# Performance work log

Hardware: AMD Instinct MI355X
Metric: run time of the kernel (lower is better)

## Reference

```python
"""Hybrid autoregressive decoder trunk: DEPTH layers of
  x = x + 1/2 * SwiGLU_1(RMSNorm(x))                         (macaron half-step before mixing)
  u = RMSNorm(x); z = u @ W_in   (columns partitioned among pooling, GLA, SSM and the 3 branch gates)
  y_pool = causal multi-scale pooling mixer (4 channel groups, trailing windows 2/4/8/16)
  y_gla  = chunked gated linear attention (4 heads, low-rank forget gate, output gate)
  y_ssm  = S5-style complex-diagonal SSM (groups of 16 channels, 64 complex states each) + GLU
  x = x + (sum_b sigmoid(gate_b(u)) * (y_b @ W_br[b])) @ W_out
  x = x + 1/2 * SwiGLU_2(RMSNorm(x))                         (macaron half-step after mixing)
followed by one final RMSNorm.
Input x: (BATCH, SEQ, D_MODEL) float32; output: (BATCH, SEQ, D_MODEL).
"""
import jax
import jax.numpy as jnp
from jax import lax
import numpy as np

D_MODEL = 2048
BATCH = 4
SEQ = 4096
DEPTH = 2

D_FF = ((8 * D_MODEL // 3 + 255) // 256) * 256
EPS = 1e-6
POOL_WIDTH = D_MODEL // 4
POOL_WINDOWS = (2, 4, 8, 16)
POOL_GROUP = POOL_WIDTH // len(POOL_WINDOWS)
GLA_HEADS = 4
GLA_WIDTH = D_MODEL // 2
GLA_DK = GLA_WIDTH // 2 // GLA_HEADS
GLA_DV = GLA_WIDTH // GLA_HEADS
GLA_GATE_RANK = 16
GLA_TAU = 16.0
GLA_CHUNK = 64
SSM_WIDTH = D_MODEL // 4
SSM_GROUP = 16
SSM_GROUPS = SSM_WIDTH // SSM_GROUP
SSM_STATE = 64
DT_MIN = 1e-3
DT_MAX = 1e-1
N_BRANCH = 3
MIX_WIDTH = POOL_WIDTH + GLA_WIDTH + SSM_WIDTH
IN_SIZES = (POOL_WIDTH, GLA_HEADS * GLA_DK, GLA_HEADS * GLA_DK, GLA_WIDTH, GLA_WIDTH,
            GLA_GATE_RANK, SSM_WIDTH, N_BRANCH * D_MODEL)
IN_WIDTH = sum(IN_SIZES)


def rms_norm(x, g):
    xf = x.astype(jnp.float32)
    y = xf * lax.rsqrt(jnp.mean(xf * xf, axis=-1, keepdims=True) + EPS)
    return (y * g.astype(jnp.float32)).astype(x.dtype)


def swiglu(x, w_gate, w_up, w_down):
    return (jax.nn.silu(x @ w_gate) * (x @ w_up)) @ w_down


def split_columns(z):
    idx = np.cumsum(IN_SIZES)[:-1].tolist()
    return jnp.split(z, idx, axis=-1)


def pool_mixer(x, w_group, scale):
    """x: (B,S,POOL_WIDTH). Per group: trailing mean over window w (cumulative-sum form,
    count excludes positions before the sequence start) minus the token, then a per-group
    linear map and a per-channel scale."""
    B, S, _ = x.shape
    xf = x.astype(jnp.float32).reshape(B, S, len(POOL_WINDOWS), POOL_GROUP)
    csum = jnp.cumsum(xf, axis=1)
    pos = jnp.arange(1, S + 1, dtype=jnp.float32)
    means = []
    for i, w in enumerate(POOL_WINDOWS):
        c = csum[:, :, i]
        lagged = jnp.pad(c, ((0, 0), (w, 0), (0, 0)))[:, :S]
        means.append((c - lagged) / jnp.minimum(pos, float(w))[:, None])
    mean = jnp.stack(means, axis=2)
    mixed = jnp.einsum('bsgc,gcd->bsgd', mean - xf, w_group.astype(jnp.float32))
    return (mixed.reshape(B, S, POOL_WIDTH) * scale.astype(jnp.float32)).astype(x.dtype)


def gla_mixer(q, k, v, r, gate_lr, w_gate2, gate_bias, norm_gain):
    """Chunked gated linear attention. q,k: (B,S,H*dk); v,r: (B,S,H*dv); gate_lr: (B,S,rank).
    S_t = diag(alpha_t) S_{t-1} + k_t^T v_t, o_t = q_t S_t, alpha_t = sigmoid(.)^(1/tau)."""
    B, S, _ = q.shape
    H, C = GLA_HEADS, GLA_CHUNK
    N = S // C
    f32 = jnp.float32
    log_a = jax.nn.log_sigmoid((gate_lr @ w_gate2 + gate_bias).astype(f32)) / GLA_TAU

    def chunks(t, d):
        return t.reshape(B, N, C, H, d).transpose(0, 3, 1, 2, 4)

    qc = chunks(q.astype(f32), GLA_DK) * (GLA_DK ** -0.5)
    kc = chunks(k.astype(f32), GLA_DK)
    vc = chunks(v.astype(f32), GLA_DV)
    bc = jnp.cumsum(chunks(log_a, GLA_DK), axis=3)
    b_last = bc[:, :, :, C - 1:C, :]
    b_mid = bc[:, :, :, C // 2 - 1:C // 2, :]
    causal = jnp.tril(jnp.ones((C, C), dtype=bool))
    scores = jnp.einsum('bhnid,bhnjd->bhnij', qc * jnp.exp(bc - b_mid), kc * jnp.exp(b_mid - bc))
    scores = jnp.where(causal, scores, 0.0)
    o_intra = jnp.einsum('bhnij,bhnjv->bhniv', scores, vc)
    q_dec = qc * jnp.exp(bc)
    kv = jnp.einsum('bhncd,bhncv->nbhdv', kc * jnp.exp(b_last - bc), vc)
    chunk_decay = jnp.exp(b_last[:, :, :, 0, :]).transpose(2, 0, 1, 3)

    def step(state, inp):
        dec, kv_n = inp
        return dec[..., None] * state + kv_n, state

    _, states = lax.scan(step, jnp.zeros((B, H, GLA_DK, GLA_DV), f32), (chunk_decay, kv))
    o_inter = jnp.einsum('bhncd,nbhdv->bhncv', q_dec, states)
    o = (o_intra + o_inter).transpose(0, 2, 3, 1, 4).reshape(B, S, H, GLA_DV)
    o = o * lax.rsqrt(jnp.mean(o * o, axis=-1, keepdims=True) + EPS)
    o = o.reshape(B, S, GLA_WIDTH) * norm_gain.astype(f32)
    return (o * jax.nn.silu(r.astype(f32))).astype(q.dtype)


def s5_mixer(x, a_re, a_im, log_dt, b_re, b_im, c_re, c_im, d, w_glu):
    """x: (B,S,SSM_WIDTH). Each group of 16 channels drives one 64-dim complex-diagonal state
    (MIMO). ZOH: A_bar = exp(dt*A), B_bar = (A_bar - 1)/A * B. y = Re(C h) + D x, then GLU."""
    B, S, _ = x.shape
    f32 = jnp.float32
    a_re, a_im = a_re.astype(f32), a_im.astype(f32)
    b_re, b_im = b_re.astype(f32), b_im.astype(f32)
    xf = x.astype(f32)
    xg = xf.reshape(B, S, SSM_GROUPS, SSM_GROUP)
    dt = jnp.exp(log_dt.astype(f32))[:, None]
    mag = jnp.exp(dt * a_re)
    ab_re = mag * jnp.cos(dt * a_im)
    ab_im = mag * jnp.sin(dt * a_im)
    den = a_re * a_re + a_im * a_im
    f_re = ((ab_re - 1.0) * a_re + ab_im * a_im) / den
    f_im = (ab_im * a_re - (ab_re - 1.0) * a_im) / den
    bb_re = f_re[..., None] * b_re - f_im[..., None] * b_im
    bb_im = f_re[..., None] * b_im + f_im[..., None] * b_re
    u_re = jnp.einsum('bsgh,gph->bsgp', xg, bb_re)
    u_im = jnp.einsum('bsgh,gph->bsgp', xg, bb_im)

    def combine(e1, e2):
        a1r, a1i, h1r, h1i = e1
        a2r, a2i, h2r, h2i = e2
        return (a2r * a1r - a2i * a1i, a2r * a1i + a2i * a1r,
                a2r * h1r - a2i * h1i + h2r, a2r * h1i + a2i * h1r + h2i)

    def scan_one(ur, ui):
        ar = jnp.broadcast_to(ab_re, ur.shape)
        ai = jnp.broadcast_to(ab_im, ur.shape)
        _, _, hr, hi = lax.associative_scan(combine, (ar, ai, ur, ui), axis=0)
        return hr, hi

    h_re, h_im = jax.vmap(scan_one)(u_re, u_im)
    y = (jnp.einsum('bsgp,ghp->bsgh', h_re, c_re.astype(f32))
         - jnp.einsum('bsgp,ghp->bsgh', h_im, c_im.astype(f32)))
    y = y.reshape(B, S, SSM_WIDTH) + d.astype(f32) * xf
    y = jax.nn.gelu(y)
    y = y * jax.nn.sigmoid(y @ w_glu.astype(f32))
    return y.astype(x.dtype)


def _normal(key, shape, std):
    return jax.random.normal(key, shape, jnp.float32) * std


def setup_inputs(seed: int = 0) -> dict:
    key = jax.random.key(seed)
    k = jax.random.split(key, 32)
    L, D, F = DEPTH, D_MODEL, D_FF
    G, P, HG = SSM_GROUPS, SSM_STATE, SSM_GROUP
    nq = len(POOL_WINDOWS)
    a_im = jnp.pi * jnp.arange(P, dtype=jnp.float32)
    return {
        'x': _normal(k[0], (BATCH, SEQ, D), 1.0),
        'ffn1_norm': 1.0 + _normal(k[1], (L, D), 0.02),
        'ffn1_w_gate': _normal(k[2], (L, D, F), D ** -0.5),
        'ffn1_w_up': _normal(k[3], (L, D, F), D ** -0.5),
        'ffn1_w_down': _normal(k[4], (L, F, D), F ** -0.5),
        'mix_norm': 1.0 + _normal(k[5], (L, D), 0.02),
        'w_in': _normal(k[6], (L, D, IN_WIDTH), D ** -0.5),
        'pool_w': _normal(k[7], (L, nq, POOL_GROUP, POOL_GROUP), POOL_GROUP ** -0.5),
        'pool_scale': 1.0 + _normal(k[8], (L, POOL_WIDTH), 0.1),
        'gla_w_gate2': _normal(k[9], (L, GLA_GATE_RANK, GLA_HEADS * GLA_DK), GLA_GATE_RANK ** -0.5),
        'gla_gate_bias': _normal(k[10], (L, GLA_HEADS * GLA_DK), 0.01),
        'gla_norm': 1.0 + _normal(k[11], (L, GLA_WIDTH), 0.02),
        'ssm_a_re': -0.5 + _normal(k[12], (L, G, P), 0.01),
        'ssm_a_im': a_im + _normal(k[13], (L, G, P), 0.01),
        'ssm_log_dt': jax.random.uniform(k[14], (L, G), jnp.float32,
                                         float(np.log(DT_MIN)), float(np.log(DT_MAX))),
        'ssm_b_re': _normal(k[15], (L, G, P, HG), (2 * HG) ** -0.5),
        'ssm_b_im': _normal(k[16], (L, G, P, HG), (2 * HG) ** -0.5),
        'ssm_c_re': _normal(k[17], (L, G, HG, P), (2 * P) ** -0.5),
        'ssm_c_im': _normal(k[18], (L, G, HG, P), (2 * P) ** -0.5),
        'ssm_d': _normal(k[19], (L, SSM_WIDTH), 1.0),
        'ssm_w_glu': _normal(k[20], (L, SSM_WIDTH, SSM_WIDTH), SSM_WIDTH ** -0.5),
        'w_branch': _normal(k[21], (L, MIX_WIDTH, D), (MIX_WIDTH // 2) ** -0.5),
        'w_out': _normal(k[22], (L, D, D), D ** -0.5),
        'ffn2_norm': 1.0 + _normal(k[23], (L, D), 0.02),
        'ffn2_w_gate': _normal(k[24], (L, D, F), D ** -0.5),
        'ffn2_w_up': _normal(k[25], (L, D, F), D ** -0.5),
        'ffn2_w_down': _normal(k[26], (L, F, D), F ** -0.5),
        'final_norm': 1.0 + _normal(k[27], (D,), 0.02),
    }


def reference(x, ffn1_norm, ffn1_w_gate, ffn1_w_up, ffn1_w_down, mix_norm, w_in,
              pool_w, pool_scale, gla_w_gate2, gla_gate_bias, gla_norm,
              ssm_a_re, ssm_a_im, ssm_log_dt, ssm_b_re, ssm_b_im, ssm_c_re, ssm_c_im,
              ssm_d, ssm_w_glu, w_branch, w_out,
              ffn2_norm, ffn2_w_gate, ffn2_w_up, ffn2_w_down, final_norm):
    B, S, D = x.shape
    p0, p1 = POOL_WIDTH, POOL_WIDTH + GLA_WIDTH
    for l in range(DEPTH):
        x = x + 0.5 * swiglu(rms_norm(x, ffn1_norm[l]), ffn1_w_gate[l], ffn1_w_up[l], ffn1_w_down[l])
        u = rms_norm(x, mix_norm[l])
        z = u @ w_in[l]
        p_in, q, k, v, r, g_lr, s_in, gate_logits = split_columns(z)
        y_pool = pool_mixer(p_in, pool_w[l], pool_scale[l])
        y_gla = gla_mixer(q, k, v, r, g_lr, gla_w_gate2[l], gla_gate_bias[l], gla_norm[l])
        y_ssm = s5_mixer(s_in, ssm_a_re[l], ssm_a_im[l], ssm_log_dt[l], ssm_b_re[l], ssm_b_im[l],
                         ssm_c_re[l], ssm_c_im[l], ssm_d[l], ssm_w_glu[l])
        gates = jax.nn.sigmoid(gate_logits.astype(jnp.float32)).astype(x.dtype).reshape(B, S, N_BRANCH, D)
        wb = w_branch[l]
        merged = (gates[:, :, 0] * (y_pool @ wb[:p0])
                  + gates[:, :, 1] * (y_gla @ wb[p0:p1])
                  + gates[:, :, 2] * (y_ssm @ wb[p1:]))
        x = x + merged @ w_out[l]
        x = x + 0.5 * swiglu(rms_norm(x, ffn2_norm[l]), ffn2_w_gate[l], ffn2_w_up[l], ffn2_w_down[l])
    return rms_norm(x, final_norm)
```

## Files before the change

### kernel.hip

```cpp
#include <hip/hip_runtime.h>
#include <hip/hip_cooperative_groups.h>
#include <cstdio>
#include <cstdint>
namespace cg = cooperative_groups;

#ifndef MK_MULTI_LAUNCH
#define MK_MULTI_LAUNCH 0
#endif

#define LAS __attribute__((address_space(3)))
typedef unsigned short bf16_t;
typedef short bf16x8 __attribute__((ext_vector_type(8)));
typedef float f32x4 __attribute__((ext_vector_type(4)));
typedef unsigned u32x4 __attribute__((ext_vector_type(4)));
typedef unsigned u32x2 __attribute__((ext_vector_type(2)));

constexpr int T = 16384, DM = 2048, FF = 5632, SEQ = 4096;
constexpr int ZW = 10240;
constexpr int ZC_POOL = 0, ZC_Q = 512, ZC_K = 1024, ZC_V = 1536, ZC_R = 2560, ZC_S = 3584, ZC_G = 4096;
constexpr int YC_GLA = 512, YC_SSM = 1536;
constexpr int INW = 10256;
constexpr float EPS = 1e-6f;

constexpr size_t MiB = 1u << 20;
constexpr size_t WS_RSS = 0;
constexpr size_t WS_BAR = 917504;
constexpr size_t WS_WGT = 1 * MiB;
constexpr size_t WS_L64 = 1 * MiB + 131072;
constexpr size_t WS_GLR = 2 * MiB;
constexpr size_t WS_DEC = 3 * MiB;
constexpr size_t WS_KT = 4 * MiB;
constexpr size_t WS_E = 5 * MiB;
constexpr size_t WS_HC = 9 * MiB;
constexpr size_t WS_MET = 11 * MiB;
constexpr size_t WS_MCT = 19 * MiB;
constexpr size_t WS_YS = 27 * MiB;
constexpr size_t WS_W1U = 43 * MiB, WS_W1D = 87 * MiB, WS_WIN = 109 * MiB, WS_WBR = 149 * MiB, WS_WO = 157 * MiB, WS_WGLU = 165 * MiB;
constexpr size_t WS_W2U = 166 * MiB, WS_W2D = 210 * MiB;
constexpr size_t WS_XB = 232 * MiB, WS_Y = 296 * MiB, WS_MB = 360 * MiB, WS_KV = 424 * MiB, WS_Z = 488 * MiB, WS_END = 808 * MiB;

constexpr int LDS_BYTES = 147456;

__device__ __forceinline__ unsigned f2bf(float f) { unsigned u = __float_as_uint(f); return (u + 0x7fffu + ((u >> 16) & 1u)) >> 16; }
__device__ __forceinline__ float bf2f(unsigned short b) { return __uint_as_float(((unsigned)b) << 16); }
__device__ __forceinline__ unsigned pk2(float lo, float hi) { return f2bf(lo) | (f2bf(hi) << 16); }
__device__ __forceinline__ float bflo(unsigned w) { return __uint_as_float(w << 16); }
__device__ __forceinline__ float bfhi(unsigned w) { return __uint_as_float(w & 0xffff0000u); }
__device__ __forceinline__ float wave_sum(float v) {
#pragma unroll
    for (int o = 1; o < 64; o <<= 1) v += __shfl_xor(v, o);
    return v;
}
__device__ __forceinline__ float sigmoid_f(float x) { return __builtin_amdgcn_rcpf(1.f + __expf(-x)); }
__device__ __forceinline__ float gelu_tanh_f(float x) {
    const float u = 0.7978845608028654f * (x + 0.044715f * x * x * x);
    const float t = 1.f - 2.f * __builtin_amdgcn_rcpf(1.f + __expf(2.f * u));
    return 0.5f * x * (1.f + t);
}
#define LDS_WAIT() asm volatile("s_waitcnt lgkmcnt(0)" ::: "memory")
__device__ __forceinline__ int otid() { int t = threadIdx.x; asm volatile("" : "+v"(t)); return t; }
__device__ __forceinline__ f32x4 mfma16(bf16x8 a, bf16x8 b, f32x4 c) { return __builtin_amdgcn_mfma_f32_16x16x32_bf16(a, b, c, 0, 0, 0); }

namespace pg8 {
constexpr int BM = 256, BK = 64, HALF = 128, HTB = HALF * BK * 2, STAGE_BYTES = 8 * HTB, NXCD = 8, WGM = 8;
__host__ __device__ __forceinline__ int lds_byte(int r, int c) { const int st = (r >> 4) * 2 + (c >> 5), rr = r & 15, cc = c & 31, ob = rr * 64 + cc * 2; return st * 1024 + (ob ^ (((ob >> 9) & 1) << 5)); }
__host__ __device__ __forceinline__ void stage_rc(int b, int& R, int& C) { const int st = b / 1024, sb = b % 1024, swz = sb ^ (((sb >> 9) & 1) << 5); R = (st >> 1) * 16 + swz / 64; C = (st & 1) * 32 + (swz % 64) / 2; }
__host__ __device__ __forceinline__ int perm32(int rho) { const int n = rho >> 4, i = rho & 15; return 8 * (i >> 2) + 4 * n + (i & 3); }

struct Unit { int pm, pn; };
struct Gemm { const bf16_t* A; const bf16_t* Bt; int M, N, K, lda, ldb; };

struct StaticOrder {
    int nM, nN, nwg, G, c;
    __device__ void init(int M, int N, int G_, int c_) { nM = M / BM; nN = N / BM; nwg = nM * nN; G = G_; c = c_; }
    __device__ bool next(int i, Unit& u) const {
        const long L = (long)i * G + c; if (L >= nwg) return false;
        int wgid = (int)L; { const int q = nwg / NXCD, r = nwg % NXCD, xcd = wgid % NXCD, off = wgid / NXCD; wgid = (xcd < r ? xcd * (q + 1) : r * (q + 1) + (xcd - r) * q) + off; }
        const int nig = WGM * nN, gid = wgid / nig, fm = gid * WGM, gsz = (nM - fm) < WGM ? (nM - fm) : WGM;
        u.pm = fm + ((wgid % nig) % gsz); u.pn = (wgid % nig) / gsz; return true;
    }
};

template <class Epi>
__device__ __forceinline__ void gemm_phase(LAS unsigned char* lds, const Gemm g, const StaticOrder& S, const Epi& E) {
    const int tid = otid(), wid = __builtin_amdgcn_readfirstlane(tid >> 6), lane = tid & 63, wr = wid >> 2, wc = wid & 3, fr = lane & 15, fq = lane >> 4;
    const int nt = g.K / BK;
    unsigned voffA[2], voffB[2];
#pragma unroll
    for (int i = 0; i < 2; ++i) { int R, C; stage_rc(tid * 16 + i * 8192, R, C); const int Rb = (R & ~31) + perm32(R & 31);
        voffA[i] = (unsigned)(R * g.lda + C) * 2u; voffB[i] = (unsigned)(Rb * g.ldb + C) * 2u; }
    const size_t kstep = (size_t)(BK * 2);
    const size_t hstepA = (size_t)HALF * g.lda * 2, hstepB = (size_t)HALF * g.ldb * 2;
    const size_t tstepA = 2 * hstepA, tstepB = 2 * hstepB;
    const unsigned ldsw = (unsigned)wid * 1024u;
    const int aoff = lds_byte(wr * 64 + fr, fq * 8), boff = lds_byte(wc * 32 + fr, fq * 8);
#define PG8_SA(b, h) (((b) * 2 + (h)) * HTB)
#define PG8_SB(b, h) ((4 + (b) * 2 + (h)) * HTB)
#define PG8_STAGE(bufoff, gbase, voff) do { _Pragma("unroll") for (int _i = 0; _i < 2; ++_i) \
        __builtin_amdgcn_global_load_lds((const unsigned*)((const char*)(gbase) + (voff)[_i]), (LAS unsigned*)(lds + (bufoff) + ldsw + _i * 8192), 16, 0, 0); } while (0)
#define PG8_LDA(dst, b, h) do { _Pragma("unroll") for (int m = 0; m < 4; ++m) _Pragma("unroll") for (int k = 0; k < 2; ++k) dst[m][k] = *(const LAS bf16x8*)(lds + PG8_SA(b, h) + aoff + m * 2048 + k * 1024); } while (0)
#define PG8_LDB(dst, b, h) do { _Pragma("unroll") for (int n = 0; n < 2; ++n) _Pragma("unroll") for (int k = 0; k < 2; ++k) dst[n][k] = *(const LAS bf16x8*)(lds + PG8_SB(b, h) + boff + n * 2048 + k * 1024); } while (0)
#define PG8_MMA(ai, bj, At, Bt) do { __builtin_amdgcn_s_setprio(1); _Pragma("unroll") for (int m = 0; m < 4; ++m) _Pragma("unroll") for (int n = 0; n < 2; ++n) _Pragma("unroll") for (int k = 0; k < 2; ++k) \
        acc[ai][bj][m][n] = __builtin_amdgcn_mfma_f32_16x16x32_bf16(Bt[n][k], At[m][k], acc[ai][bj][m][n], 0, 0, 0); __builtin_amdgcn_s_setprio(0); } while (0)
#define PG8_WAIT_V(n) asm volatile("s_waitcnt vmcnt(" #n ")" ::: "memory")
#define PG8_WAIT_L(n) asm volatile("s_waitcnt lgkmcnt(" #n ")" ::: "memory")
#define PG8_BAR __builtin_amdgcn_s_barrier()
#define PG8_SCHED __builtin_amdgcn_sched_barrier(0)
    Unit cur, nxt; int ui = 0;
    if (!S.next(0, cur)) return;
    f32x4 acc[2][2][4][2];
#pragma unroll
    for (int a = 0; a < 2; ++a)
#pragma unroll
        for (int b = 0; b < 2; ++b)
#pragma unroll
            for (int m = 0; m < 4; ++m)
#pragma unroll
                for (int n = 0; n < 2; ++n) acc[a][b][m][n] = (f32x4){0.f, 0.f, 0.f, 0.f};
    bf16x8 At[4][2], B0[2][2], B1[2][2];
    const char* cA = (const char*)g.A + (size_t)cur.pm * tstepA; const char* cB = (const char*)g.Bt + (size_t)cur.pn * tstepB;
    PG8_STAGE(PG8_SB(0, 0), cB, voffB); PG8_STAGE(PG8_SB(0, 1), cB + hstepB, voffB); PG8_STAGE(PG8_SA(0, 0), cA, voffA); PG8_STAGE(PG8_SA(0, 1), cA + hstepA, voffA);
    if (wr == 1) PG8_BAR;
    PG8_WAIT_V(2); PG8_BAR;
    PG8_STAGE(PG8_SB(1, 0), cB + kstep, voffB); PG8_STAGE(PG8_SA(1, 0), cA + kstep, voffA); PG8_STAGE(PG8_SB(1, 1), cB + hstepB + kstep, voffB);
    PG8_WAIT_V(6); PG8_BAR;
    for (;;) {
        const bool has_next = S.next(ui + 1, nxt);
        const char* nA = has_next ? (const char*)g.A + (size_t)nxt.pm * tstepA : cA; const char* nB = has_next ? (const char*)g.Bt + (size_t)nxt.pn * tstepB : cB;
        for (int t = 0; t < nt; t += 2) {
            const bool last = (t == nt - 2);
            const char* a1 = cA + (size_t)(t + 1) * kstep;
            const char* a2 = last ? nA : cA + (size_t)(t + 2) * kstep; const char* b2 = last ? nB : cB + (size_t)(t + 2) * kstep;
            const char* a3 = a2 + kstep; const char* b3 = b2 + kstep;
            PG8_LDB(B0, 0, 0); PG8_LDB(B1, 0, 1); PG8_SCHED; PG8_LDA(At, 0, 0); PG8_STAGE(PG8_SA(1, 1), a1 + hstepA, voffA);
            PG8_WAIT_V(8); PG8_WAIT_L(0); PG8_BAR; PG8_MMA(0, 0, At, B0); PG8_MMA(0, 1, At, B1); PG8_BAR; PG8_SCHED;
            PG8_LDA(At, 0, 1); PG8_STAGE(PG8_SB(0, 0), b2, voffB); PG8_STAGE(PG8_SB(0, 1), b2 + hstepB, voffB); PG8_STAGE(PG8_SA(0, 0), a2, voffA);
            PG8_WAIT_V(8); PG8_WAIT_L(0); PG8_BAR; PG8_MMA(1, 0, At, B0); PG8_MMA(1, 1, At, B1); PG8_BAR; PG8_SCHED;
            PG8_LDB(B0, 1, 0); PG8_LDB(B1, 1, 1); PG8_SCHED; PG8_LDA(At, 1, 0); PG8_STAGE(PG8_SA(0, 1), a2 + hstepA, voffA);
            PG8_WAIT_V(8); PG8_WAIT_L(0); PG8_BAR; PG8_MMA(0, 0, At, B0); PG8_MMA(0, 1, At, B1); PG8_BAR; PG8_SCHED;
            PG8_LDA(At, 1, 1); PG8_STAGE(PG8_SB(1, 0), b3, voffB); PG8_STAGE(PG8_SB(1, 1), b3 + hstepB, voffB); PG8_STAGE(PG8_SA(1, 0), a3, voffA);
            PG8_WAIT_V(8); PG8_WAIT_L(0); PG8_BAR; PG8_MMA(1, 0, At, B0); PG8_MMA(1, 1, At, B1); PG8_BAR; PG8_SCHED;
        }
        if (wr == 0) PG8_BAR;
        E(acc, cur, wr, wc, fr, fq);
        if (!has_next) break;
#pragma unroll
        for (int a = 0; a < 2; ++a)
#pragma unroll
            for (int b = 0; b < 2; ++b)
#pragma unroll
                for (int m = 0; m < 4; ++m)
#pragma unroll
                    for (int n = 0; n < 2; ++n) acc[a][b][m][n] = (f32x4){0.f, 0.f, 0.f, 0.f};
        cur = nxt; cA = nA; cB = nB; ++ui;
        if (wr == 1) PG8_BAR;
    }
    PG8_WAIT_V(0);
    PG8_BAR;
#undef PG8_SA
#undef PG8_SB
#undef PG8_STAGE
#undef PG8_LDA
#undef PG8_LDB
#undef PG8_MMA
#undef PG8_WAIT_V
#undef PG8_WAIT_L
#undef PG8_BAR
#undef PG8_SCHED
}

typedef const f32x4 (&AccRef)[2][2][4][2];

struct EpiFfnUp {
    bf16_t* H; const unsigned long long* rss;
    __device__ __forceinline__ void operator()(AccRef acc, const Unit& u, int wr, int wc, int fr, int fq) const {
        const int row0 = u.pm * BM + wr * 64 + fr, col0 = u.pn * 128 + wc * 32 + 8 * fq;
#pragma unroll
        for (int ai = 0; ai < 2; ++ai)
#pragma unroll
            for (int m = 0; m < 4; ++m) {
                const int row = row0 + ai * HALF + m * 16;
                const float rinv = rsqrtf((float)rss[row] * (1.f / (16777216.f * DM)) + EPS);
                float h[8];
#pragma unroll
                for (int n = 0; n < 2; ++n)
#pragma unroll
                    for (int j = 0; j < 4; ++j) { const float gg = acc[ai][0][m][n][j] * rinv, uu = acc[ai][1][m][n][j] * rinv; h[n * 4 + j] = gg * uu * sigmoid_f(gg); }
                u32x4 o; o.x = pk2(h[0], h[1]); o.y = pk2(h[2], h[3]); o.z = pk2(h[4], h[5]); o.w = pk2(h[6], h[7]);
                *(u32x4*)(H + (size_t)row * FF + col0) = o;
            }
    }
};
struct EpiWin {
    bf16_t* Z; const unsigned long long* rss;
    __device__ __forceinline__ void operator()(AccRef acc, const Unit& u, int wr, int wc, int fr, int fq) const {
        const int row0 = u.pm * BM + wr * 64 + fr, col0 = u.pn * BM + wc * 32 + 8 * fq;
        const bool sg = u.pn >= 16;
#pragma unroll
        for (int ai = 0; ai < 2; ++ai)
#pragma unroll
            for (int m = 0; m < 4; ++m) {
                const int row = row0 + ai * HALF + m * 16;
                const float rinv = rsqrtf((float)rss[row] * (1.f / (16777216.f * DM)) + EPS);
#pragma unroll
                for (int bj = 0; bj < 2; ++bj) {
                    float h[8];
#pragma unroll
                    for (int n = 0; n < 2; ++n)
#pragma unroll
                        for (int j = 0; j < 4; ++j) { const float v = acc[ai][bj][m][n][j] * rinv; h[n * 4 + j] = sg ? sigmoid_f(v) : v; }
                    u32x4 o; o.x = pk2(h[0], h[1]); o.y = pk2(h[2], h[3]); o.z = pk2(h[4], h[5]); o.w = pk2(h[6], h[7]);
                    *(u32x4*)(Z + (size_t)row * ZW + col0 + bj * HALF) = o;
                }
            }
    }
};
struct EpiResid {
    const float* xin; float* xout; bf16_t* XB; unsigned long long* rssn; float scale;
    __device__ __forceinline__ void operator()(AccRef acc, const Unit& u, int wr, int wc, int fr, int fq) const {
        const int row0 = u.pm * BM + wr * 64 + fr, col0 = u.pn * BM + wc * 32 + 8 * fq;
#pragma unroll
        for (int ai = 0; ai < 2; ++ai)
#pragma unroll
            for (int m = 0; m < 4; ++m) {
                const int row = row0 + ai * HALF + m * 16;
                float ss = 0.f;
#pragma unroll
                for (int bj = 0; bj < 2; ++bj) {
                    const size_t off = (size_t)row * DM + col0 + bj * HALF;
                    f32x4 x0 = *(const f32x4*)(xin + off), x1 = *(const f32x4*)(xin + off + 4);
                    x0 = x0 + acc[ai][bj][m][0] * scale; x1 = x1 + acc[ai][bj][m][1] * scale;
                    *(f32x4*)(xout + off) = x0; *(f32x4*)(xout + off + 4) = x1;
                    u32x4 o; o.x = pk2(x0[0], x0[1]); o.y = pk2(x0[2], x0[3]); o.z = pk2(x1[0], x1[1]); o.w = pk2(x1[2], x1[3]);
                    *(u32x4*)(XB + off) = o;
                    ss += x0[0] * x0[0] + x0[1] * x0[1] + x0[2] * x0[2] + x0[3] * x0[3] + x1[0] * x1[0] + x1[1] * x1[1] + x1[2] * x1[2] + x1[3] * x1[3];
                }
                ss += __shfl_xor(ss, 16); ss += __shfl_xor(ss, 32);
                if (fq == 0) atomicAdd(rssn + row, (unsigned long long)(ss * 16777216.f));
            }
    }
};
struct EpiBranch {
    const bf16_t* G; bf16_t* MB; int accum;
    __device__ __forceinline__ void operator()(AccRef acc, const Unit& u, int wr, int wc, int fr, int fq) const {
        const int row0 = u.pm * BM + wr * 64 + fr, col0 = u.pn * BM + wc * 32 + 8 * fq;
#pragma unroll
        for (int ai = 0; ai < 2; ++ai)
#pragma unroll
            for (int m = 0; m < 4; ++m) {
                const int row = row0 + ai * HALF + m * 16;
#pragma unroll
                for (int bj = 0; bj < 2; ++bj) {
                    const int col = col0 + bj * HALF;
                    const u32x4 gv = *(const u32x4*)(G + (size_t)row * ZW + col);
                    u32x4 pv = (u32x4){0u, 0u, 0u, 0u};
                    if (accum) pv = *(const u32x4*)(MB + (size_t)row * DM + col);
                    const f32x4 a0 = acc[ai][bj][m][0], a1 = acc[ai][bj][m][1];
                    u32x4 o;
                    o.x = pk2(bflo(pv.x) + bflo(gv.x) * a0[0], bfhi(pv.x) + bfhi(gv.x) * a0[1]);
                    o.y = pk2(bflo(pv.y) + bflo(gv.y) * a0[2], bfhi(pv.y) + bfhi(gv.y) * a0[3]);
                    o.z = pk2(bflo(pv.z) + bflo(gv.z) * a1[0], bfhi(pv.z) + bfhi(gv.z) * a1[1]);
                    o.w = pk2(bflo(pv.w) + bflo(gv.w) * a1[2], bfhi(pv.w) + bfhi(gv.w) * a1[3]);
                    *(u32x4*)(MB + (size_t)row * DM + col) = o;
                }
            }
    }
};
struct EpiGlu {
    const bf16_t* YS; bf16_t* Y;
    __device__ __forceinline__ void operator()(AccRef acc, const Unit& u, int wr, int wc, int fr, int fq) const {
        const int row0 = u.pm * BM + wr * 64 + fr, col0 = u.pn * BM + wc * 32 + 8 * fq;
#pragma unroll
        for (int ai = 0; ai < 2; ++ai)
#pragma unroll
            for (int m = 0; m < 4; ++m) {
                const int row = row0 + ai * HALF + m * 16;
#pragma unroll
                for (int bj = 0; bj < 2; ++bj) {
                    const int col = col0 + bj * HALF;
                    const u32x4 yv = *(const u32x4*)(YS + (size_t)row * 512 + col);
                    const f32x4 a0 = acc[ai][bj][m][0], a1 = acc[ai][bj][m][1];
                    u32x4 o;
                    o.x = pk2(bflo(yv.x) * sigmoid_f(a0[0]), bfhi(yv.x) * sigmoid_f(a0[1]));
                    o.y = pk2(bflo(yv.y) * sigmoid_f(a0[2]), bfhi(yv.y) * sigmoid_f(a0[3]));
                    o.z = pk2(bflo(yv.z) * sigmoid_f(a1[0]), bfhi(yv.z) * sigmoid_f(a1[1]));
                    o.w = pk2(bflo(yv.w) * sigmoid_f(a1[2]), bfhi(yv.w) * sigmoid_f(a1[3]));
                    *(u32x4*)(Y + (size_t)row * DM + YC_SSM + col) = o;
                }
            }
    }
};
}

struct Args { const float* in[28]; float* out; unsigned char* ws; int ph_lo, ph_hi; };
enum { I_X = 0, I_F1N, I_F1G, I_F1U, I_F1D, I_MIXN, I_WIN, I_POOLW, I_POOLS, I_GW2, I_GB, I_GNORM, I_ARE, I_AIM, I_LDT, I_BRE, I_BIM, I_CRE, I_CIM,
       I_SD, I_WGLU, I_WBR, I_WOUT, I_F2N, I_F2G, I_F2U, I_F2D, I_FINN };

__device__ __forceinline__ void tr_item(const float* W, int ldw, int col0, const float* ksc, bf16_t* WT, int ldt, int drow, int k0, int n0, float* scr, int lane) {
#pragma unroll 8
    for (int i = 0; i < 32; ++i) { const int kk = 2 * i + (lane >> 5); float v = W[(size_t)(k0 + kk) * ldw + col0 + n0 + (lane & 31)]; if (ksc) v *= ksc[k0 + kk]; scr[kk * 33 + (lane & 31)] = v; }
    LDS_WAIT();
    const int c = lane & 7;
#pragma unroll
    for (int j = 0; j < 4; ++j) { const int n = (lane >> 3) + 8 * j; const float* s = scr + (8 * c) * 33 + n;
        u32x4 o; o.x = pk2(s[0 * 33], s[1 * 33]); o.y = pk2(s[2 * 33], s[3 * 33]); o.z = pk2(s[4 * 33], s[5 * 33]); o.w = pk2(s[6 * 33], s[7 * 33]);
        *(u32x4*)(WT + (size_t)(drow + n) * ldt + k0 + 8 * c) = o; }
    LDS_WAIT();
}
__device__ __forceinline__ bool tr_try(int& r, const float* W, int ldw, int K, int N, int col0, const float* ksc, bf16_t* WT, int ldt, int drow0, int mode, float* scr, int lane) {
    const int nblk = N / 32, items = (K / 64) * nblk;
    if (r >= items) { r -= items; return false; }
    const int kb = r / nblk, n0 = (r % nblk) * 32;
    const int drow = drow0 + (mode ? ((n0 >> 7) * 256 + (n0 & 127)) : n0);
    tr_item(W, ldw, col0, ksc, WT, ldt, drow, kb * 64, n0, scr, lane);
    return true;
}

__device__ __forceinline__ void cpow_d(double th, double la, int j, double& pr, double& pi) {
    const double y = th * (double)j;
    const double kq = __builtin_rint(y * 0.63661977236758134308);
    double r = __builtin_fma(-kq, 1.57079632679489655800, y); r = __builtin_fma(-kq, 6.12323399573676603587e-17, r);
    const double r2 = r * r;
    double s = 1.0 - r2 / 272.0; s = 1.0 - r2 / 210.0 * s; s = 1.0 - r2 / 156.0 * s; s = 1.0 - r2 / 110.0 * s; s = 1.0 - r2 / 72.0 * s; s = 1.0 - r2 / 42.0 * s; s = 1.0 - r2 / 20.0 * s; s = 1.0 - r2 / 6.0 * s; s *= r;
    double c = 1.0 - r2 / 240.0; c = 1.0 - r2 / 182.0 * c; c = 1.0 - r2 / 132.0 * c; c = 1.0 - r2 / 90.0 * c; c = 1.0 - r2 / 56.0 * c; c = 1.0 - r2 / 30.0 * c; c = 1.0 - r2 / 12.0 * c; c = 1.0 - r2 / 2.0 * c;
    const int q = ((int)kq) & 3;
    double sn = s, cs = c;
    if (q == 1) { sn = c; cs = -s; } else if (q == 2) { sn = -s; cs = -c; } else if (q == 3) { sn = -c; cs = s; }
    const double x = la * (double)j * (1.0 / 64.0);
    double e = 1.0 + x / 10.0; e = 1.0 + x / 9.0 * e; e = 1.0 + x / 8.0 * e; e = 1.0 + x / 7.0 * e; e = 1.0 + x / 6.0 * e; e = 1.0 + x / 5.0 * e; e = 1.0 + x / 4.0 * e; e = 1.0 + x / 3.0 * e; e = 1.0 + x / 2.0 * e; e = 1.0 + x * e;
#pragma unroll
    for (int i = 0; i < 6; ++i) e = e * e;
    pr = e * cs; pi = e * sn;
}

__device__ __forceinline__ void phase_prep(const Args& a, int l, unsigned char* lds, int G) {
    const int tid = otid(), lane = tid & 63, wave = tid >> 6;
    unsigned char* ws = a.ws;
    const int gw = blockIdx.x * 8 + wave, NGW = G * 8;
    float* scr = (float*)(lds + wave * 16384);
    const float* f1n = a.in[I_F1N] + (size_t)l * DM; const float* f2n = a.in[I_F2N] + (size_t)l * DM; const float* mxn = a.in[I_MIXN] + (size_t)l * DM;
    const float* f1g = a.in[I_F1G] + (size_t)l * DM * FF; const float* f1u = a.in[I_F1U] + (size_t)l * DM * FF; const float* f1d = a.in[I_F1D] + (size_t)l * FF * DM;
    const float* f2g = a.in[I_F2G] + (size_t)l * DM * FF; const float* f2u = a.in[I_F2U] + (size_t)l * DM * FF; const float* f2d = a.in[I_F2D] + (size_t)l * FF * DM;
    const float* win = a.in[I_WIN] + (size_t)l * DM * INW; const float* wbr = a.in[I_WBR] + (size_t)l * DM * DM; const float* wout = a.in[I_WOUT] + (size_t)l * DM * DM;
    const float* wglu = a.in[I_WGLU] + (size_t)l * 512 * 512;
    constexpr int IT_FU = (DM / 64) * (FF / 32), IT_FD = (FF / 64) * (DM / 32), IT_WA = (DM / 64) * (3584 / 32), IT_WB = (DM / 64) * (6656 / 32),
                  IT_BR = (1536 / 64) * (DM / 32), IT_WO = (DM / 64) * (DM / 32), IT_GL = (512 / 64) * (512 / 32);
    constexpr int IT_TOTAL = 4 * IT_FU + 2 * IT_FD + IT_WA + IT_WB + IT_BR + IT_WO + IT_GL;
    for (int it = gw; it < IT_TOTAL; it += NGW) {
        int r = it;
        if (tr_try(r, f1g, FF, DM, FF, 0, f1n, (bf16_t*)(ws + WS_W1U), DM, 0, 1, scr, lane)) continue;
        if (tr_try(r, f1u, FF, DM, FF, 0, f1n, (bf16_t*)(ws + WS_W1U), DM, 128, 1, scr, lane)) continue;
        if (tr_try(r, f2g, FF, DM, FF, 0, f2n, (bf16_t*)(ws + WS_W2U), DM, 0, 1, scr, lane)) continue;
        if (tr_try(r, f2u, FF, DM, FF, 0, f2n, (bf16_t*)(ws + WS_W2U), DM, 128, 1, scr, lane)) continue;
        if (tr_try(r, f1d, DM, FF, DM, 0, nullptr, (bf16_t*)(ws + WS_W1D), FF, 0, 0, scr, lane)) continue;
        if (tr_try(r, f2d, DM, FF, DM, 0, nullptr, (bf16_t*)(ws + WS_W2D), FF, 0, 0, scr, lane)) continue;
        if (tr_try(r, win, INW, DM, 3584, 0, mxn, (bf16_t*)(ws + WS_WIN), DM, 0, 0, scr, lane)) continue;
        if (tr_try(r, win, INW, DM, 6656, 3600, mxn, (bf16_t*)(ws + WS_WIN), DM, 3584, 0, scr, lane)) continue;
        if (tr_try(r, wbr + (size_t)512 * DM, DM, 1536, DM, 0, nullptr, (bf16_t*)(ws + WS_WBR) + 512, DM, 0, 0, scr, lane)) continue;
        if (tr_try(r, wout, DM, DM, DM, 0, nullptr, (bf16_t*)(ws + WS_WO), DM, 0, 0, scr, lane)) continue;
        tr_try(r, wglu, 512, 512, 512, 0, nullptr, (bf16_t*)(ws + WS_WGLU), 512, 0, 0, scr, lane);
    }
    {
        const float* pw = a.in[I_POOLW] + (size_t)l * 4 * 128 * 128; const float* ps = a.in[I_POOLS] + (size_t)l * 512;
        bf16_t* WbT = (bf16_t*)(ws + WS_WBR);
        for (int n = blockIdx.x; n < DM; n += G) {
            const int k = tid, g = k >> 7;
            const float* pr = pw + (size_t)k * 128;
            float s = 0.f;
#pragma unroll 8
            for (int d = 0; d < 128; ++d) s += pr[d] * ps[g * 128 + d] * wbr[(size_t)(g * 128 + d) * DM + n];
            WbT[(size_t)n * DM + k] = (bf16_t)f2bf(s);
        }
    }
    {
        bf16_t* WGT = (bf16_t*)(ws + WS_WGT);
        for (int i = blockIdx.x * 512 + tid; i < 16 * DM; i += G * 512) { const int j = i >> 11, k = i & 2047; WGT[i] = (bf16_t)f2bf(mxn[k] * win[(size_t)k * INW + 3584 + j]); }
    }
    {
        const float* are = a.in[I_ARE] + (size_t)l * 32 * 64; const float* aim = a.in[I_AIM] + (size_t)l * 32 * 64; const float* ldt = a.in[I_LDT] + (size_t)l * 32;
        const float* bre = a.in[I_BRE] + (size_t)l * 32 * 64 * 16; const float* bim = a.in[I_BIM] + (size_t)l * 32 * 64 * 16;
        const float* cre = a.in[I_CRE] + (size_t)l * 32 * 16 * 64; const float* cim = a.in[I_CIM] + (size_t)l * 32 * 16 * 64;
        const float* sd = a.in[I_SD] + (size_t)l * 512;
        bf16_t* KT = (bf16_t*)(ws + WS_KT); bf16_t* MET = (bf16_t*)(ws + WS_MET); bf16_t* MCT = (bf16_t*)(ws + WS_MCT); float* L64 = (float*)(ws + WS_L64);
        float* s_pw = (float*)lds;
        float* s_f = s_pw + 128;
        float* s_bbr = s_f + 128;
        float* s_bbi = s_bbr + 1024;
        __syncthreads();
        for (int it = blockIdx.x; it < 32 * 65; it += G) {
            const int g = it / 65, j = it % 65;
            if (tid < 64) {
                const int p = tid;
                const double dt = (double)expf(ldt[g]);
                const double ar = (double)are[g * 64 + p], ai = (double)aim[g * 64 + p];
                double pr, pi, l1r, l1i;
                cpow_d(dt * ai, dt * ar, j, pr, pi);
                cpow_d(dt * ai, dt * ar, 1, l1r, l1i);
                const double den = ar * ar + ai * ai;
                const double fr = ((l1r - 1.0) * ar + l1i * ai) / den, fi = (l1i * ar - (l1r - 1.0) * ai) / den;
                s_pw[2 * p] = (float)pr; s_pw[2 * p + 1] = (float)pi; s_f[2 * p] = (float)fr; s_f[2 * p + 1] = (float)fi;
                if (j == 64) { L64[(g * 64 + p) * 2] = (float)pr; L64[(g * 64 + p) * 2 + 1] = (float)pi; }
            }
            __syncthreads();
#pragma unroll
            for (int i = 0; i < 2; ++i) { const int idx = tid + i * 512, p = idx >> 4; const float fr = s_f[2 * p], fi = s_f[2 * p + 1];
                const float br = bre[(size_t)g * 1024 + idx], bi = bim[(size_t)g * 1024 + idx];
                s_bbr[idx] = fr * br - fi * bi; s_bbi[idx] = fr * bi + fi * br; }
            __syncthreads();
            if (j < 64) {
                if (tid < 256) {
                    const int h = tid >> 4, hp = tid & 15; float s = 0.f;
                    for (int p = 0; p < 64; ++p) { const float cr = cre[(size_t)(g * 16 + h) * 64 + p], ci = cim[(size_t)(g * 16 + h) * 64 + p], pr = s_pw[2 * p], pi = s_pw[2 * p + 1];
                        const float wr = cr * pr - ci * pi, wi = cr * pi + ci * pr; s += wr * s_bbr[p * 16 + hp] - wi * s_bbi[p * 16 + hp]; }
                    if (j == 0 && h == hp) s += sd[g * 16 + h];
                    KT[((size_t)(g * 64 + j) * 16 + h) * 16 + hp] = (bf16_t)f2bf(s);
                }
#pragma unroll
                for (int i = 0; i < 2; ++i) { const int idx = tid + i * 512, p = idx >> 4, hp = idx & 15; const float pr = s_pw[2 * p], pi = s_pw[2 * p + 1], br = s_bbr[idx], bi = s_bbi[idx];
                    const int jp = 63 - j;
                    MET[((size_t)(g * 128 + p) * 64 + jp) * 16 + hp] = (bf16_t)f2bf(pr * br - pi * bi);
                    MET[((size_t)(g * 128 + 64 + p) * 64 + jp) * 16 + hp] = (bf16_t)f2bf(pr * bi + pi * br); }
            }
            if (j >= 1) {
                const int sp = j - 1;
#pragma unroll
                for (int i = 0; i < 2; ++i) { const int idx = tid + i * 512, h = idx >> 6, p = idx & 63; const float cr = cre[(size_t)(g * 16 + h) * 64 + p], ci = cim[(size_t)(g * 16 + h) * 64 + p], pr = s_pw[2 * p], pi = s_pw[2 * p + 1];
                    const size_t base = ((size_t)g * 1024 + sp * 16 + h) * 128;
                    MCT[base + p] = (bf16_t)f2bf(cr * pr - ci * pi); MCT[base + 64 + p] = (bf16_t)f2bf(-(cr * pi + ci * pr)); }
            }
            __syncthreads();
        }
    }
    if (l == 0) {
        const float* x = a.in[I_X]; bf16_t* XB = (bf16_t*)(ws + WS_XB); unsigned long long* rss = (unsigned long long*)(ws + WS_RSS);
        for (int row = gw; row < T; row += NGW) {
            const f32x4* xr = (const f32x4*)(x + (size_t)row * DM) + lane; u32x2* o = (u32x2*)(XB + (size_t)row * DM) + lane;
            float ss = 0.f;
#pragma unroll
            for (int i = 0; i < 8; ++i) { const f32x4 v = xr[64 * i]; ss += v[0] * v[0] + v[1] * v[1] + v[2] * v[2] + v[3] * v[3]; u32x2 w; w.x = pk2(v[0], v[1]); w.y = pk2(v[2], v[3]); o[64 * i] = w; }
            ss = wave_sum(ss);
            if (lane == 0) rss[row] = (unsigned long long)(ss * 16777216.f);
        }
        for (int i = blockIdx.x * 512 + tid; i < 6 * T; i += G * 512) rss[T + i] = 0ull;
    }
}

__device__ __forceinline__ void phase_glr(const Args& a, const unsigned long long* rss, int G) {
    const int tid = otid(), lane = tid & 63, wave = tid >> 6, r16 = lane & 15, quad = lane >> 4;
    const int gw = blockIdx.x * 8 + wave, NGW = G * 8;
    const bf16_t* XB = (const bf16_t*)(a.ws + WS_XB); const bf16_t* WGT = (const bf16_t*)(a.ws + WS_WGT); float* GLR = (float*)(a.ws + WS_GLR);
    for (int task = gw; task < T / 16; task += NGW) {
        const int r0 = task * 16;
        f32x4 acc = (f32x4){0.f, 0.f, 0.f, 0.f};
        const bf16_t* ap = XB + (size_t)(r0 + r16) * DM + quad * 8; const bf16_t* bp = WGT + (size_t)r16 * DM + quad * 8;
#pragma unroll 8
        for (int kb = 0; kb < 64; ++kb) acc = mfma16(*(const bf16x8*)(ap + kb * 32), *(const bf16x8*)(bp + kb * 32), acc);
#pragma unroll
        for (int i = 0; i < 4; ++i) { const int row = r0 + quad * 4 + i; GLR[(size_t)row * 16 + r16] = acc[i] * rsqrtf((float)rss[row] * (1.f / (16777216.f * DM)) + EPS); }
    }
}

__device__ __forceinline__ void phase_pool(const Args& a, int G) {
    const bf16_t* Z = (const bf16_t*)(a.ws + WS_Z); bf16_t* Y = (bf16_t*)(a.ws + WS_Y);
    for (int idx = blockIdx.x * 512 + otid(); idx < T * 64; idx += G * 512) {
        const int t = idx >> 6, c0 = (idx & 63) * 8, w = 2 << (c0 >> 7), s = t & (SEQ - 1);
        const int cnt = (s + 1) < w ? (s + 1) : w;
        float sum[8], x0[8];
#pragma unroll
        for (int i = 0; i < 8; ++i) sum[i] = 0.f;
        for (int j = 0; j < cnt; ++j) {
            const u32x4 v = *(const u32x4*)(Z + (size_t)(t - j) * ZW + ZC_POOL + c0);
            const float f[8] = {bflo(v.x), bfhi(v.x), bflo(v.y), bfhi(v.y), bflo(v.z), bfhi(v.z), bflo(v.w), bfhi(v.w)};
#pragma unroll
            for (int i = 0; i < 8; ++i) { sum[i] += f[i]; if (j == 0) x0[i] = f[i]; }
        }
        const float inv = 1.f / (float)cnt;
        u32x4 o; o.x = pk2(sum[0] * inv - x0[0], sum[1] * inv - x0[1]); o.y = pk2(sum[2] * inv - x0[2], sum[3] * inv - x0[3]);
        o.z = pk2(sum[4] * inv - x0[4], sum[5] * inv - x0[5]); o.w = pk2(sum[6] * inv - x0[6], sum[7] * inv - x0[7]);
        *(u32x4*)(Y + (size_t)t * DM + c0) = o;
    }
}

constexpr int OFF_BC = 0, OFF_QP = 32768, OFF_KP = 50176, OFF_OB = 0, OFF_QD = 67584, OFF_VT = 84992, OFF_PB = 121856, OFF_GL = 131072, OFF_TOT = 135168;
constexpr int PQ = 136, PV = 72, POB = 260;

__device__ __forceinline__ void gla_bc(const Args& a, int l, unsigned char* lds, int t0, int h) {
    const int tid = otid(), d = tid & 127, jq = tid >> 7;
    float* BC = (float*)(lds + OFF_BC); float* GL = (float*)(lds + OFF_GL); float* TOT = (float*)(lds + OFF_TOT);
    const float* GLR = (const float*)(a.ws + WS_GLR);
    const float* w2 = a.in[I_GW2] + (size_t)l * 16 * 512; const float* gb = a.in[I_GB] + (size_t)l * 512;
    for (int i = tid; i < 1024; i += 512) GL[i] = GLR[(size_t)t0 * 16 + i];
    float w[16];
#pragma unroll
    for (int r = 0; r < 16; ++r) w[r] = w2[r * 512 + h * 128 + d];
    const float bias = gb[h * 128 + d];
    __syncthreads();
    float run = 0.f;
#pragma unroll 4
    for (int jj = 0; jj < 16; ++jj) {
        const int j = jq * 16 + jj;
        float z = bias;
#pragma unroll
        for (int r = 0; r < 16; ++r) z += GL[j * 16 + r] * w[r];
        const float la = (fminf(z, 0.f) - __logf(1.f + __expf(-fabsf(z)))) * (1.f / 16.f);
        run += la; BC[j * 128 + d] = run;
    }
    TOT[jq * 128 + d] = run;
    __syncthreads();
    float off = 0.f;
    for (int q = 0; q < jq; ++q) off += TOT[q * 128 + d];
    if (jq > 0) {
#pragma unroll 4
        for (int jj = 0; jj < 16; ++jj) BC[(jq * 16 + jj) * 128 + d] += off;
    }
    __syncthreads();
}

__device__ __forceinline__ void gla_kv_unit(const Args& a, int l, unsigned char* lds, int unit) {
    const int tid = otid(), lane = tid & 63, wave = tid >> 6, r16 = lane & 15, quad = lane >> 4;
    const int bh = unit >> 6, n = unit & 63, b = bh >> 2, h = bh & 3, t0 = b * SEQ + n * 64;
    const bf16_t* Z = (const bf16_t*)(a.ws + WS_Z); bf16_t* KV = (bf16_t*)(a.ws + WS_KV); float* DEC = (float*)(a.ws + WS_DEC);
    gla_bc(a, l, lds, t0, h);
    const float* BC = (const float*)(lds + OFF_BC); bf16_t* KTl = (bf16_t*)(lds + OFF_QP); bf16_t* VT = (bf16_t*)(lds + OFF_VT);
    {
        const int d = tid & 127, jq = tid >> 7; const float bl = BC[63 * 128 + d];
#pragma unroll 4
        for (int jj = 0; jj < 16; ++jj) { const int j = jq * 16 + jj; const float kv = bf2f(Z[(size_t)(t0 + j) * ZW + ZC_K + h * 128 + d]);
            KTl[d * PV + j] = (bf16_t)f2bf(kv * __expf(bl - BC[j * 128 + d])); }
        if (jq == 0) DEC[(size_t)unit * 128 + d] = __expf(bl);
        const int v = tid & 255, jh = tid >> 8;
#pragma unroll 4
        for (int jj = 0; jj < 32; ++jj) { const int j = jh * 32 + jj; VT[v * PV + j] = Z[(size_t)(t0 + j) * ZW + ZC_V + h * 256 + v]; }
    }
    __syncthreads();
    f32x4 acc[8][2];
#pragma unroll
    for (int i = 0; i < 8; ++i) { acc[i][0] = (f32x4){0.f, 0.f, 0.f, 0.f}; acc[i][1] = (f32x4){0.f, 0.f, 0.f, 0.f}; }
#pragma unroll
    for (int kb = 0; kb < 2; ++kb) {
        bf16x8 bf[2];
#pragma unroll
        for (int v2 = 0; v2 < 2; ++v2) bf[v2] = *(const bf16x8*)(VT + ((wave * 2 + v2) * 16 + r16) * PV + kb * 32 + quad * 8);
#pragma unroll
        for (int db = 0; db < 8; ++db) { const bf16x8 af = *(const bf16x8*)(KTl + (db * 16 + r16) * PV + kb * 32 + quad * 8);
            acc[db][0] = mfma16(af, bf[0], acc[db][0]); acc[db][1] = mfma16(af, bf[1], acc[db][1]); }
    }
#pragma unroll
    for (int db = 0; db < 8; ++db)
#pragma unroll
        for (int v2 = 0; v2 < 2; ++v2) { const int v = (wave * 2 + v2) * 16 + r16; u32x2 o; o.x = pk2(acc[db][v2][0], acc[db][v2][1]); o.y = pk2(acc[db][v2][2], acc[db][v2][3]);
            *(u32x2*)(KV + ((size_t)unit * 256 + v) * 128 + db * 16 + quad * 4) = o; }
    __syncthreads();
}

__device__ __forceinline__ void gla_scan(const Args& a, int G) {
    bf16_t* KV = (bf16_t*)(a.ws + WS_KV); const float* DEC = (const float*)(a.ws + WS_DEC);
    for (int id = blockIdx.x * 512 + otid(); id < 16 * 256 * 32; id += G * 512) {
        const int bh = id >> 13, v = (id >> 5) & 255, d0 = (id & 31) * 4;
        float s0 = 0.f, s1 = 0.f, s2 = 0.f, s3 = 0.f;
#pragma unroll 8
        for (int n = 0; n < 64; ++n) {
            const int unit = bh * 64 + n;
            u32x2* p = (u32x2*)(KV + ((size_t)unit * 256 + v) * 128 + d0);
            const u32x2 kv = *p; const f32x4 dc = *(const f32x4*)(DEC + (size_t)unit * 128 + d0);
            u32x2 o; o.x = pk2(s0, s1); o.y = pk2(s2, s3); *p = o;
            s0 = dc[0] * s0 + bflo(kv.x); s1 = dc[1] * s1 + bfhi(kv.x); s2 = dc[2] * s2 + bflo(kv.y); s3 = dc[3] * s3 + bfhi(kv.y);
        }
    }
}

__device__ __forceinline__ void gla_out_unit(const Args& a, int l, unsigned char* lds, int unit) {
    const int tid = otid(), lane = tid & 63, wave = tid >> 6, r16 = lane & 15, quad = lane >> 4;
    const int bh = unit >> 6, n = unit & 63, b = bh >> 2, h = bh & 3, t0 = b * SEQ + n * 64;
    const bf16_t* Z = (const bf16_t*)(a.ws + WS_Z); const bf16_t* KV = (const bf16_t*)(a.ws + WS_KV); bf16_t* Y = (bf16_t*)(a.ws + WS_Y);
    gla_bc(a, l, lds, t0, h);
    const float* BC = (const float*)(lds + OFF_BC);
    bf16_t* QP = (bf16_t*)(lds + OFF_QP); bf16_t* KP = (bf16_t*)(lds + OFF_KP); bf16_t* QD = (bf16_t*)(lds + OFF_QD); bf16_t* VT = (bf16_t*)(lds + OFF_VT); bf16_t* PB = (bf16_t*)(lds + OFF_PB);
    float* OB = (float*)(lds + OFF_OB);
    {
        const int d = tid & 127, jq = tid >> 7; const float bm = BC[31 * 128 + d];
#pragma unroll 4
        for (int jj = 0; jj < 16; ++jj) { const int j = jq * 16 + jj; const float bcv = BC[j * 128 + d];
            const float qv = bf2f(Z[(size_t)(t0 + j) * ZW + ZC_Q + h * 128 + d]) * 0.08838834764831845f, kv = bf2f(Z[(size_t)(t0 + j) * ZW + ZC_K + h * 128 + d]);
            QP[j * PQ + d] = (bf16_t)f2bf(qv * __expf(bcv - bm)); KP[j * PQ + d] = (bf16_t)f2bf(kv * __expf(bm - bcv)); QD[j * PQ + d] = (bf16_t)f2bf(qv * __expf(bcv)); }
        const int v = tid & 255, jh = tid >> 8;
#pragma unroll 4
        for (int jj = 0; jj < 32; ++jj) { const int j = jh * 32 + jj; VT[v * PV + j] = Z[(size_t)(t0 + j) * ZW + ZC_V + h * 256 + v]; }
    }
    __syncthreads();
    {
        const int ib = wave >> 1;
#pragma unroll
        for (int jbi = 0; jbi < 2; ++jbi) {
            const int jb = (wave & 1) * 2 + jbi;
            f32x4 sc = (f32x4){0.f, 0.f, 0.f, 0.f};
            if (jb <= ib) {
#pragma unroll
                for (int kb = 0; kb < 4; ++kb) sc = mfma16(*(const bf16x8*)(QP + (ib * 16 + r16) * PQ + kb * 32 + quad * 8), *(const bf16x8*)(KP + (jb * 16 + r16) * PQ + kb * 32 + quad * 8), sc);
            }
#pragma unroll
            for (int i = 0; i < 4; ++i) { const int row = ib * 16 + quad * 4 + i, col = jb * 16 + r16; PB[row * PV + col] = (bf16_t)f2bf(col <= row ? sc[i] : 0.f); }
        }
    }
    __syncthreads();
    f32x4 acc[4][2];
#pragma unroll
    for (int i = 0; i < 4; ++i) { acc[i][0] = (f32x4){0.f, 0.f, 0.f, 0.f}; acc[i][1] = (f32x4){0.f, 0.f, 0.f, 0.f}; }
#pragma unroll
    for (int kb = 0; kb < 2; ++kb) {
        bf16x8 bf[2];
#pragma unroll
        for (int v2 = 0; v2 < 2; ++v2) bf[v2] = *(const bf16x8*)(VT + ((wave * 2 + v2) * 16 + r16) * PV + kb * 32 + quad * 8);
#pragma unroll
        for (int ib = 0; ib < 4; ++ib) { const bf16x8 af = *(const bf16x8*)(PB + (ib * 16 + r16) * PV + kb * 32 + quad * 8);
            acc[ib][0] = mfma16(af, bf[0], acc[ib][0]); acc[ib][1] = mfma16(af, bf[1], acc[ib][1]); }
    }
#pragma unroll
    for (int kb = 0; kb < 4; ++kb) {
        bf16x8 bf[2];
#pragma unroll
        for (int v2 = 0; v2 < 2; ++v2) bf[v2] = *(const bf16x8*)(KV + ((size_t)unit * 256 + (wave * 2 + v2) * 16 + r16) * 128 + kb * 32 + quad * 8);
#pragma unroll
        for (int ib = 0; ib < 4; ++ib) { const bf16x8 af = *(const bf16x8*)(QD + (ib * 16 + r16) * PQ + kb * 32 + quad * 8);
            acc[ib][0] = mfma16(af, bf[0], acc[ib][0]); acc[ib][1] = mfma16(af, bf[1], acc[ib][1]); }
    }
#pragma unroll
    for (int ib = 0; ib < 4; ++ib)
#pragma unroll
        for (int v2 = 0; v2 < 2; ++v2)
#pragma unroll
            for (int i = 0; i < 4; ++i) OB[(ib * 16 + quad * 4 + i) * POB + (wave * 2 + v2) * 16 + r16] = acc[ib][v2][i];
    __syncthreads();
    {
        const float* gn = a.in[I_GNORM] + (size_t)l * 1024 + h * 256 + lane * 4;
        const f32x4 gain = *(const f32x4*)gn;
#pragma unroll 2
        for (int rr = 0; rr < 8; ++rr) {
            const int i = wave * 8 + rr;
            const f32x4 v = *(const f32x4*)(OB + i * POB + lane * 4);
            const float ss = wave_sum(v[0] * v[0] + v[1] * v[1] + v[2] * v[2] + v[3] * v[3]);
            const float rinv = rsqrtf(ss * (1.f / 256.f) + EPS);
            const u32x2 rv = *(const u32x2*)(Z + (size_t)(t0 + i) * ZW + ZC_R + h * 256 + lane * 4);
            const float r0 = bflo(rv.x), r1 = bfhi(rv.x), r2 = bflo(rv.y), r3 = bfhi(rv.y);
            u32x2 o; o.x = pk2(v[0] * rinv * gain[0] * r0 * sigmoid_f(r0), v[1] * rinv * gain[1] * r1 * sigmoid_f(r1));
            o.y = pk2(v[2] * rinv * gain[2] * r2 * sigmoid_f(r2), v[3] * rinv * gain[3] * r3 * sigmoid_f(r3));
            *(u32x2*)(Y + (size_t)(t0 + i) * DM + YC_GLA + h * 256 + lane * 4) = o;
        }
    }
    __syncthreads();
}

__device__ __forceinline__ void ssm_end_unit(const Args& a, int unit) {
    const int tid = otid(), lane = tid & 63, wave = tid >> 6, r16 = lane & 15, quad = lane >> 4;
    const int g = unit >> 2, rb = unit & 3;
    const bf16_t* Z = (const bf16_t*)(a.ws + WS_Z); const bf16_t* MET = (const bf16_t*)(a.ws + WS_MET); float* E = (float*)(a.ws + WS_E);
    const int crow = rb * 64 + (wave & 3) * 16, qg = (wave >> 2) * 64;
    const int ch = (quad & 1) * 8, jo = quad >> 1;
    f32x4 acc[4];
#pragma unroll
    for (int i = 0; i < 4; ++i) acc[i] = (f32x4){0.f, 0.f, 0.f, 0.f};
    const bf16_t* ap = Z + (size_t)((crow + r16) * 64 + jo) * ZW + ZC_S + g * 16 + ch;
    const bf16_t* bp = MET + ((size_t)(g * 128 + qg + r16) * 64 + jo) * 16 + ch;
#pragma unroll 4
    for (int kb = 0; kb < 32; ++kb) {
        const bf16x8 af = *(const bf16x8*)(ap + (size_t)kb * 2 * ZW);
#pragma unroll
        for (int nb = 0; nb < 4; ++nb) acc[nb] = mfma16(af, *(const bf16x8*)(bp + (size_t)nb * 16 * 1024 + kb * 32), acc[nb]);
    }
#pragma unroll
    for (int nb = 0; nb < 4; ++nb)
#pragma unroll
        for (int i = 0; i < 4; ++i) E[((size_t)(crow + quad * 4 + i) * 32 + g) * 128 + qg + nb * 16 + r16] = acc[nb][i];
}
__device__ __forceinline__ void ssm_scan(const Args& a, int id) {
    const int b = id >> 11, g = (id >> 6) & 31, p = id & 63;
    const float* E = (const float*)(a.ws + WS_E); bf16_t* HC = (bf16_t*)(a.ws + WS_HC); const float* L64 = (const float*)(a.ws + WS_L64);
    const float lr = L64[(g * 64 + p) * 2], li = L64[(g * 64 + p) * 2 + 1];
    float hr = 0.f, hi = 0.f;
#pragma unroll 8
    for (int n = 0; n < 64; ++n) {
        const size_t base = ((size_t)(b * 64 + n) * 32 + g) * 128;
        HC[base + p] = (bf16_t)f2bf(hr); HC[base + 64 + p] = (bf16_t)f2bf(hi);
        const float er = E[base + p], ei = E[base + 64 + p];
        const float nr = lr * hr - li * hi + er, ni = lr * hi + li * hr + ei;
        hr = nr; hi = ni;
    }
}
__device__ __forceinline__ void ssm_out_unit(const Args& a, int unit) {
    const int tid = otid(), lane = tid & 63, wave = tid >> 6, r16 = lane & 15, quad = lane >> 4;
    const int g = unit >> 4, cb = unit & 15;
    const bf16_t* Z = (const bf16_t*)(a.ws + WS_Z); const bf16_t* KT = (const bf16_t*)(a.ws + WS_KT); const bf16_t* MCT = (const bf16_t*)(a.ws + WS_MCT);
    const bf16_t* HC = (const bf16_t*)(a.ws + WS_HC); bf16_t* YS = (bf16_t*)(a.ws + WS_YS);
    const int ch = (quad & 1) * 8, jo = quad >> 1;
    f32x4 acc[2][4];
#pragma unroll
    for (int i = 0; i < 2; ++i)
#pragma unroll
        for (int k = 0; k < 4; ++k) acc[i][k] = (f32x4){0.f, 0.f, 0.f, 0.f};
    const int kbn = cb * 2 + 2;
    for (int kb = 0; kb < kbn; ++kb) {
        const int jp = kb * 2 + jo;
        bf16x8 af[2];
#pragma unroll
        for (int rk = 0; rk < 2; ++rk) af[rk] = *(const bf16x8*)(Z + (size_t)((wave * 32 + rk * 16 + r16) * 64 + jp) * ZW + ZC_S + g * 16 + ch);
#pragma unroll
        for (int nb = 0; nb < 4; ++nb) {
            const int sp = cb * 4 + nb, dl = sp - jp;
            if (kb * 2 > sp) continue;
            bf16x8 bf = (bf16x8){0, 0, 0, 0, 0, 0, 0, 0};
            if (dl >= 0) bf = *(const bf16x8*)(KT + ((size_t)(g * 64 + dl) * 16 + r16) * 16 + ch);
            acc[0][nb] = mfma16(af[0], bf, acc[0][nb]); acc[1][nb] = mfma16(af[1], bf, acc[1][nb]);
        }
    }
#pragma unroll
    for (int kb = 0; kb < 4; ++kb) {
        bf16x8 af[2];
#pragma unroll
        for (int rk = 0; rk < 2; ++rk) af[rk] = *(const bf16x8*)(HC + ((size_t)(wave * 32 + rk * 16 + r16) * 32 + g) * 128 + kb * 32 + quad * 8);
#pragma unroll
        for (int nb = 0; nb < 4; ++nb) { const bf16x8 bf = *(const bf16x8*)(MCT + ((size_t)g * 1024 + (cb * 4 + nb) * 16 + r16) * 128 + kb * 32 + quad * 8);
            acc[0][nb] = mfma16(af[0], bf, acc[0][nb]); acc[1][nb] = mfma16(af[1], bf, acc[1][nb]); }
    }
#pragma unroll
    for (int rk = 0; rk < 2; ++rk)
#pragma unroll
        for (int nb = 0; nb < 4; ++nb)
#pragma unroll
            for (int i = 0; i < 4; ++i) { const int chunk = wave * 32 + rk * 16 + quad * 4 + i, t = chunk * 64 + cb * 4 + nb;
                YS[(size_t)t * 512 + g * 16 + r16] = (bf16_t)f2bf(gelu_tanh_f(acc[rk][nb][i])); }
}

__device__ __forceinline__ void phase_final(const Args& a, int G) {
    const int tid = otid(), lane = tid & 63, wave = tid >> 6;
    const int gw = blockIdx.x * 8 + wave, NGW = G * 8;
    const unsigned long long* rss = (const unsigned long long*)(a.ws + WS_RSS) + (size_t)6 * T; const float* gf = a.in[I_FINN];
    for (int row = gw; row < T; row += NGW) {
        const float rinv = rsqrtf((float)rss[row] * (1.f / (16777216.f * DM)) + EPS);
        f32x4* xr = (f32x4*)(a.out + (size_t)row * DM) + lane; const f32x4* gr = (const f32x4*)gf + lane;
#pragma unroll
        for (int i = 0; i < 8; ++i) { f32x4 v = xr[64 * i]; const f32x4 gg = gr[64 * i]; v = v * rinv * gg; xr[64 * i] = v; }
    }
}


#define XB_TMO      128
#define XB_XCNT(j)  (256  + 64 * (j))
#define XB_XSUB(j)  (1280 + 64 * (j))
#define XB_XGEN(j)  (2304 + 64 * (j))
#define XB_TOP      3328
#define XB_TOPGEN   3392
#define XCD_BAR_WORDS 3456
#define XB_SPIN_CAP (1u << 18)
__device__ __forceinline__ unsigned xb_ld(unsigned* p)              { return __hip_atomic_load(p, __ATOMIC_RELAXED, __HIP_MEMORY_SCOPE_AGENT); }
__device__ __forceinline__ unsigned xb_add(unsigned* p, unsigned v) { return __hip_atomic_fetch_add(p, v, __ATOMIC_RELAXED, __HIP_MEMORY_SCOPE_AGENT); }
__device__ __forceinline__ unsigned xb_xcc_id() { return (unsigned)__builtin_amdgcn_s_getreg((3 << 11) | 20) & 0xFu; }
#define XB_SPIN(cond, bar) do { unsigned _sp = 0; while (cond) { __builtin_amdgcn_s_sleep(1); \
    if ((++_sp & 255u) == 0u) { if (xb_ld(&(bar)[XB_TMO])) break; if (_sp > XB_SPIN_CAP) { atomicAdd(&(bar)[XB_TMO], 1u); break; } } } } while (0)
struct XcdBarrier { unsigned* bar; unsigned x; volatile LAS unsigned* st; };
__device__ __forceinline__ XcdBarrier xcd_barrier_post(unsigned* bar, volatile LAS unsigned* st) {
    XcdBarrier b; b.bar = bar; b.x = xb_xcc_id(); b.st = st;
    if (threadIdx.x == 0) (void)xb_add(&bar[XB_XCNT(b.x)], 1u);
    return b;
}
__device__ __forceinline__ void xcd_barrier_complete(unsigned* bar, unsigned x, unsigned& nloc, unsigned& nx) {
    const unsigned G = gridDim.x * gridDim.y * gridDim.z;
    unsigned sum, cnt, mine, sp = 0u;
    for (;;) {
        sum = 0u; cnt = 0u; mine = 0u;
#pragma unroll
        for (unsigned j = 0; j < 16; ++j) { const unsigned c = xb_ld(&bar[XB_XCNT(j)]); sum += c; cnt += (c > 0u) ? 1u : 0u; mine = (j == x) ? c : mine; }
        if (sum == G) break;
        __builtin_amdgcn_s_sleep(1);
        if ((++sp & 255u) == 0u) { if (xb_ld(&bar[XB_TMO])) break; if (sp > XB_SPIN_CAP) { atomicAdd(&bar[XB_TMO], 1u); break; } }
    }
    nloc = mine > 0u ? mine : 1u; nx = cnt > 0u ? cnt : 1u;
}
__device__ __forceinline__ void xcd_barrier(const XcdBarrier& b) {
    asm volatile("s_waitcnt vmcnt(0)" ::: "memory");
    __syncthreads();
    if (threadIdx.x == 0) {
        unsigned* bar = b.bar;
        __builtin_amdgcn_s_waitcnt(0);
        unsigned nloc = b.st[0], nx = b.st[1];
        if (nloc == 0u) { xcd_barrier_complete(bar, b.x, nloc, nx); b.st[0] = nloc; b.st[1] = nx; }
        const unsigned old = xb_add(&bar[XB_XSUB(b.x)], 1u);
        const unsigned gen = old / nloc;
        if (old + 1u == (gen + 1u) * nloc) {
            __builtin_amdgcn_fence(__ATOMIC_RELEASE, "agent");
            asm volatile("s_waitcnt vmcnt(0)" ::: "memory");
            const unsigned og = xb_add(&bar[XB_TOP], 1u);
            const unsigned tg = og / nx;
            if (og + 1u == (tg + 1u) * nx) xb_add(&bar[XB_TOPGEN], 1u);
            else XB_SPIN(xb_ld(&bar[XB_TOPGEN]) == tg, bar);
            __builtin_amdgcn_fence(__ATOMIC_ACQUIRE, "agent");
            xb_add(&bar[XB_XGEN(b.x)], 1u);
            asm volatile("s_waitcnt vmcnt(0)" ::: "memory");
        } else {
            XB_SPIN(xb_ld(&bar[XB_XGEN(b.x)]) == gen, bar);
            __builtin_amdgcn_fence(__ATOMIC_ACQUIRE, "agent");
            asm volatile("s_waitcnt vmcnt(0)" ::: "memory");
        }
    }
    __syncthreads();
}

constexpr int PH_PER_LAYER = 12, N_PHASES = 2 * PH_PER_LAYER + 1;

__global__ void __launch_bounds__(512, 2) mega_fwd(Args a) {
    extern __shared__ __attribute__((aligned(16))) unsigned char lds[];
    cg::grid_group grid = cg::this_grid();
    const int G = gridDim.x;
    unsigned char* ws = a.ws;
    LAS unsigned char* ldsl = (LAS unsigned char*)lds;
    unsigned long long* rssb = (unsigned long long*)(ws + WS_RSS);
    volatile LAS unsigned* bst = (volatile LAS unsigned*)(ldsl + (LDS_BYTES - 64));
    if (threadIdx.x < 2) bst[threadIdx.x] = 0u;
    __syncthreads();
    XcdBarrier bar = xcd_barrier_post((unsigned*)(ws + WS_BAR), bst);
#if !MK_MULTI_LAUNCH
    if (a.ph_hi - a.ph_lo > 1) grid.sync();
#endif
    for (int ph = a.ph_lo; ph < a.ph_hi; ++ph) {
        if (ph != a.ph_lo) xcd_barrier(bar);
        if (ph == N_PHASES - 1) { phase_final(a, G); continue; }
        const int l = ph / PH_PER_LAYER, k = ph % PH_PER_LAYER;
#ifdef PROBE_K
        for (int rep = 0; rep < ((k == PROBE_K) ? 2 : 1); ++rep) {
        if (rep) xcd_barrier(bar);
#endif
        if (k == 0) {
#ifndef NO_PREP
            phase_prep(a, l, lds, G);
#endif
        } else if (k == 1 || k == 10) {
            const int second = (k == 10);
            pg8::Gemm g{(const bf16_t*)(ws + WS_XB), (const bf16_t*)(ws + (second ? WS_W2U : WS_W1U)), T, 2 * FF, DM, DM, DM};
            pg8::StaticOrder S; S.init(T, 2 * FF, G, (int)blockIdx.x);
            pg8::EpiFfnUp E{(bf16_t*)(ws + WS_Z), rssb + (size_t)(3 * l + (second ? 2 : 0)) * T};
            pg8::gemm_phase(ldsl, g, S, E);
        } else if (k == 2 || k == 11) {
            const int second = (k == 11);
            pg8::Gemm g{(const bf16_t*)(ws + WS_Z), (const bf16_t*)(ws + (second ? WS_W2D : WS_W1D)), T, DM, FF, FF, FF};
            pg8::StaticOrder S; S.init(T, DM, G, (int)blockIdx.x);
            const float* xin = (l == 0 && !second) ? a.in[I_X] : a.out;
            pg8::EpiResid E{xin, a.out, (bf16_t*)(ws + WS_XB), rssb + (size_t)(3 * l + (second ? 3 : 1)) * T, 0.5f};
            pg8::gemm_phase(ldsl, g, S, E);
        } else if (k == 3) {
            pg8::Gemm g{(const bf16_t*)(ws + WS_XB), (const bf16_t*)(ws + WS_WIN), T, ZW, DM, DM, DM};
            pg8::StaticOrder S; S.init(T, ZW, G, (int)blockIdx.x);
            pg8::EpiWin E{(bf16_t*)(ws + WS_Z), rssb + (size_t)(3 * l + 1) * T};
            pg8::gemm_phase(ldsl, g, S, E);
#ifndef NO_GLR
            phase_glr(a, rssb + (size_t)(3 * l + 1) * T, G);
#endif
        } else if (k == 4) {
#ifndef NO_GLA
            for (int u = blockIdx.x; u < 1024; u += G) gla_kv_unit(a, l, lds, u);
#endif
#ifndef NO_SSM
            for (int u = G - 1 - (int)blockIdx.x; u < 128; u += G) ssm_end_unit(a, u);
#endif
#ifndef NO_POOL
            phase_pool(a, G);
#endif
        } else if (k == 5) {
#ifndef NO_GLA
            gla_scan(a, G);
#endif
#ifndef NO_SSM
            { const int id = (G - 1 - (int)blockIdx.x) * 512 + otid(); if (id < 8192) ssm_scan(a, id); }
#endif
        } else if (k == 6) {
#ifndef NO_GLA
            for (int u = blockIdx.x; u < 1024; u += G) gla_out_unit(a, l, lds, u);
#endif
#ifndef NO_SSM
            for (int u = blockIdx.x; u < 512; u += G) ssm_out_unit(a, u);
#endif
        } else if (k == 7) {
            pg8::Gemm g{(const bf16_t*)(ws + WS_YS), (const bf16_t*)(ws + WS_WGLU), T, 512, 512, 512, 512};
            pg8::StaticOrder S; S.init(T, 512, G, (int)blockIdx.x);
            pg8::EpiGlu E{(const bf16_t*)(ws + WS_YS), (bf16_t*)(ws + WS_Y)};
            pg8::gemm_phase(ldsl, g, S, E);
        } else if (k == 8) {
            const bf16_t* Y = (const bf16_t*)(ws + WS_Y); const bf16_t* Wb = (const bf16_t*)(ws + WS_WBR); const bf16_t* Zg = (const bf16_t*)(ws + WS_Z) + ZC_G;
            pg8::StaticOrder S; S.init(T, DM, G, (int)blockIdx.x);
            { pg8::Gemm g{Y, Wb, T, DM, 512, DM, DM}; pg8::EpiBranch E{Zg, (bf16_t*)(ws + WS_MB), 0}; pg8::gemm_phase(ldsl, g, S, E); }
            { pg8::Gemm g{Y + 512, Wb + 512, T, DM, 1024, DM, DM}; pg8::EpiBranch E{Zg + 2048, (bf16_t*)(ws + WS_MB), 1}; pg8::gemm_phase(ldsl, g, S, E); }
            { pg8::Gemm g{Y + 1536, Wb + 1536, T, DM, 512, DM, DM}; pg8::EpiBranch E{Zg + 4096, (bf16_t*)(ws + WS_MB), 1}; pg8::gemm_phase(ldsl, g, S, E); }
        } else if (k == 9) {
            pg8::Gemm g{(const bf16_t*)(ws + WS_MB), (const bf16_t*)(ws + WS_WO), T, DM, DM, DM, DM};
            pg8::StaticOrder S; S.init(T, DM, G, (int)blockIdx.x);
            pg8::EpiResid E{a.out, a.out, (bf16_t*)(ws + WS_XB), rssb + (size_t)(3 * l + 2) * T, 1.0f};
            pg8::gemm_phase(ldsl, g, S, E);
        }
#ifdef PROBE_K
        }
#endif
    }
}

extern "C" void kernel_launch(void* const* d_in, const int* in_sizes, int n_in, void* d_out, int out_size, void* d_ws, size_t ws_size, hipStream_t stream) {
    static int grid = 0;
    if (grid == 0) {
        if (n_in != 28 || in_sizes[0] != T * DM || out_size != T * DM || ws_size < WS_END) {
            fprintf(stderr, "kernel_launch: unexpected problem (n_in %d, in0 %d, out %d, ws %zu, need %zu)\n", n_in, n_in > 0 ? in_sizes[0] : -1, out_size, ws_size, (size_t)WS_END);
            grid = -1; return;
        }
        int dev = 0, cus = 0, per_cu = 0;
        hipGetDevice(&dev);
        hipDeviceGetAttribute(&cus, hipDeviceAttributeMultiprocessorCount, dev);
        hipFuncSetAttribute((const void*)mega_fwd, hipFuncAttributeMaxDynamicSharedMemorySize, LDS_BYTES);
        hipOccupancyMaxActiveBlocksPerMultiprocessor(&per_cu, (const void*)mega_fwd, 512, LDS_BYTES);
        if (per_cu < 1) per_cu = 1;
        if (per_cu > 1) per_cu = 1;
        grid = cus * per_cu;
        (void)hipGetLastError();
    }
    if (grid < 0) return;
    Args a{};
    for (int i = 0; i < 28; ++i) a.in[i] = (const float*)d_in[i];
    a.out = (float*)d_out; a.ws = (unsigned char*)d_ws;
    (void)hipMemsetAsync((char*)d_ws + WS_BAR, 0, 16384, stream);
#if MK_MULTI_LAUNCH
    for (int ph = 0; ph < N_PHASES; ++ph) {
        a.ph_lo = ph; a.ph_hi = ph + 1;
        hipLaunchKernelGGL(mega_fwd, dim3(grid), dim3(512), LDS_BYTES, stream, a);
    }
#else
    a.ph_lo = 0; a.ph_hi = N_PHASES;
    void* args[] = {&a};
    hipError_t e = hipLaunchCooperativeKernel((const void*)mega_fwd, dim3(grid), dim3(512), args, LDS_BYTES, stream);
    if (e != hipSuccess) fprintf(stderr, "cooperative launch failed: %s (grid %d)\n", hipGetErrorString(e), grid);
#endif
}
```

Before: 7.812 ms.

## Vectorize weight transpose, pool, GLA staging; prefetch operands; hardcode grid size

The weight-transpose prep now uses 64x64 tiles with float4 global loads and an XOR-swizzled LDS scratch instead of strided scalar loads. The pooling phase is specialized per window size with unrolled, predicated loads in place of a variable-length loop. The GLA kernels prefetch K/V/Q/R and KV-state operands into registers before the barrier and use swizzled LDS layouts with vectorized stores. Other changes: the SSM MFMA loop is unrolled by two, polynomial divisions become reciprocal multiplies, and the grid is fixed at 256 workgroups as a compile-time constant. These changes add register pressure, and launch is refused on devices with fewer than 256 co-resident workgroups.

```diff
diff --git a/kernel.hip b/kernel.hip
--- a/kernel.hip
+++ b/kernel.hip
@@ -296,21 +296,29 @@
 enum { I_X = 0, I_F1N, I_F1G, I_F1U, I_F1D, I_MIXN, I_WIN, I_POOLW, I_POOLS, I_GW2, I_GB, I_GNORM, I_ARE, I_AIM, I_LDT, I_BRE, I_BIM, I_CRE, I_CIM,
        I_SD, I_WGLU, I_WBR, I_WOUT, I_F2N, I_F2G, I_F2U, I_F2D, I_FINN };
 
-__device__ __forceinline__ void tr_item(const float* W, int ldw, int col0, const float* ksc, bf16_t* WT, int ldt, int drow, int k0, int n0, float* scr, int lane) {
-#pragma unroll 8
-    for (int i = 0; i < 32; ++i) { const int kk = 2 * i + (lane >> 5); float v = W[(size_t)(k0 + kk) * ldw + col0 + n0 + (lane & 31)]; if (ksc) v *= ksc[k0 + kk]; scr[kk * 33 + (lane & 31)] = v; }
+__device__ __forceinline__ void tr_item(const float* W, int ldw, int col0, const float* ksc, bf16_t* WT, int ldt, int drow, int k0, int n0, unsigned* scr, int lane) {
+    const int a = lane & 15, b = lane >> 4;
+    const float* src = W + (size_t)(k0 + 2 * b) * ldw + col0 + n0 + a * 4;
+    f32x4 v[16];
+#pragma unroll
+    for (int m = 0; m < 8; ++m) { v[2 * m] = *(const f32x4*)(src + (size_t)(8 * m) * ldw); v[2 * m + 1] = *(const f32x4*)(src + (size_t)(8 * m + 1) * ldw); }
+#pragma unroll
+    for (int m = 0; m < 8; ++m) {
+        const float s0 = ksc ? ksc[k0 + 8 * m + 2 * b] : 1.f, s1 = ksc ? ksc[k0 + 8 * m + 2 * b + 1] : 1.f;
+#pragma unroll
+        for (int e = 0; e < 4; ++e) scr[(4 * a + e) * 32 + (((m ^ (a & 7)) << 2) | b)] = pk2(v[2 * m][e] * s0, v[2 * m + 1][e] * s1);
+    }
     LDS_WAIT();
-    const int c = lane & 7;
-#pragma unroll
-    for (int j = 0; j < 4; ++j) { const int n = (lane >> 3) + 8 * j; const float* s = scr + (8 * c) * 33 + n;
-        u32x4 o; o.x = pk2(s[0 * 33], s[1 * 33]); o.y = pk2(s[2 * 33], s[3 * 33]); o.z = pk2(s[4 * 33], s[5 * 33]); o.w = pk2(s[6 * 33], s[7 * 33]);
-        *(u32x4*)(WT + (size_t)(drow + n) * ldt + k0 + 8 * c) = o; }
+#pragma unroll
+    for (int j = 0; j < 8; ++j) { const int n = (lane >> 3) + 8 * j, c = lane & 7;
+        const u32x4 o = *(const u32x4*)(scr + n * 32 + ((c ^ ((n >> 2) & 7)) << 2));
+        *(u32x4*)(WT + (size_t)(drow + n) * ldt + k0 + c * 8) = o; }
     LDS_WAIT();
 }
-__device__ __forceinline__ bool tr_try(int& r, const float* W, int ldw, int K, int N, int col0, const float* ksc, bf16_t* WT, int ldt, int drow0, int mode, float* scr, int lane) {
-    const int nblk = N / 32, items = (K / 64) * nblk;
+__device__ __forceinline__ bool tr_try(int& r, const float* W, int ldw, int K, int N, int col0, const float* ksc, bf16_t* WT, int ldt, int drow0, int mode, unsigned* scr, int lane) {
+    const int nblk = N / 64, items = (K / 64) * nblk;
     if (r >= items) { r -= items; return false; }
-    const int kb = r / nblk, n0 = (r % nblk) * 32;
+    const int kb = r / nblk, n0 = (r % nblk) * 64;
     const int drow = drow0 + (mode ? ((n0 >> 7) * 256 + (n0 & 127)) : n0);
     tr_item(W, ldw, col0, ksc, WT, ldt, drow, kb * 64, n0, scr, lane);
     return true;
@@ -321,13 +329,13 @@
     const double kq = __builtin_rint(y * 0.63661977236758134308);
     double r = __builtin_fma(-kq, 1.57079632679489655800, y); r = __builtin_fma(-kq, 6.12323399573676603587e-17, r);
     const double r2 = r * r;
-    double s = 1.0 - r2 / 272.0; s = 1.0 - r2 / 210.0 * s; s = 1.0 - r2 / 156.0 * s; s = 1.0 - r2 / 110.0 * s; s = 1.0 - r2 / 72.0 * s; s = 1.0 - r2 / 42.0 * s; s = 1.0 - r2 / 20.0 * s; s = 1.0 - r2 / 6.0 * s; s *= r;
-    double c = 1.0 - r2 / 240.0; c = 1.0 - r2 / 182.0 * c; c = 1.0 - r2 / 132.0 * c; c = 1.0 - r2 / 90.0 * c; c = 1.0 - r2 / 56.0 * c; c = 1.0 - r2 / 30.0 * c; c = 1.0 - r2 / 12.0 * c; c = 1.0 - r2 / 2.0 * c;
+    double s = 1.0 - r2 * (1.0 / 272.0); s = 1.0 - r2 * (1.0 / 210.0) * s; s = 1.0 - r2 * (1.0 / 156.0) * s; s = 1.0 - r2 * (1.0 / 110.0) * s; s = 1.0 - r2 * (1.0 / 72.0) * s; s = 1.0 - r2 * (1.0 / 42.0) * s; s = 1.0 - r2 * (1.0 / 20.0) * s; s = 1.0 - r2 * (1.0 / 6.0) * s; s *= r;
+    double c = 1.0 - r2 * (1.0 / 240.0); c = 1.0 - r2 * (1.0 / 182.0) * c; c = 1.0 - r2 * (1.0 / 132.0) * c; c = 1.0 - r2 * (1.0 / 90.0) * c; c = 1.0 - r2 * (1.0 / 56.0) * c; c = 1.0 - r2 * (1.0 / 30.0) * c; c = 1.0 - r2 * (1.0 / 12.0) * c; c = 1.0 - r2 * (1.0 / 2.0) * c;
     const int q = ((int)kq) & 3;
     double sn = s, cs = c;
     if (q == 1) { sn = c; cs = -s; } else if (q == 2) { sn = -s; cs = -c; } else if (q == 3) { sn = -c; cs = s; }
-    const double x = la * (double)j * (1.0 / 64.0);
-    double e = 1.0 + x / 10.0; e = 1.0 + x / 9.0 * e; e = 1.0 + x / 8.0 * e; e = 1.0 + x / 7.0 * e; e = 1.0 + x / 6.0 * e; e = 1.0 + x / 5.0 * e; e = 1.0 + x / 4.0 * e; e = 1.0 + x / 3.0 * e; e = 1.0 + x / 2.0 * e; e = 1.0 + x * e;
+    const double x = la * (double)j * (1.0 * (1.0 / 64.0));
+    double e = 1.0 + x * (1.0 / 10.0); e = 1.0 + x * (1.0 / 9.0) * e; e = 1.0 + x * (1.0 / 8.0) * e; e = 1.0 + x * (1.0 / 7.0) * e; e = 1.0 + x * (1.0 / 6.0) * e; e = 1.0 + x * (1.0 / 5.0) * e; e = 1.0 + x * (1.0 / 4.0) * e; e = 1.0 + x * (1.0 / 3.0) * e; e = 1.0 + x * (1.0 / 2.0) * e; e = 1.0 + x * e;
 #pragma unroll
     for (int i = 0; i < 6; ++i) e = e * e;
     pr = e * cs; pi = e * sn;
@@ -337,14 +345,14 @@
     const int tid = otid(), lane = tid & 63, wave = tid >> 6;
     unsigned char* ws = a.ws;
     const int gw = blockIdx.x * 8 + wave, NGW = G * 8;
-    float* scr = (float*)(lds + wave * 16384);
+    unsigned* scr = (unsigned*)(lds + wave * 16384);
     const float* f1n = a.in[I_F1N] + (size_t)l * DM; const float* f2n = a.in[I_F2N] + (size_t)l * DM; const float* mxn = a.in[I_MIXN] + (size_t)l * DM;
     const float* f1g = a.in[I_F1G] + (size_t)l * DM * FF; const float* f1u = a.in[I_F1U] + (size_t)l * DM * FF; const float* f1d = a.in[I_F1D] + (size_t)l * FF * DM;
     const float* f2g = a.in[I_F2G] + (size_t)l * DM * FF; const float* f2u = a.in[I_F2U] + (size_t)l * DM * FF; const float* f2d = a.in[I_F2D] + (size_t)l * FF * DM;
     const float* win = a.in[I_WIN] + (size_t)l * DM * INW; const float* wbr = a.in[I_WBR] + (size_t)l * DM * DM; const float* wout = a.in[I_WOUT] + (size_t)l * DM * DM;
     const float* wglu = a.in[I_WGLU] + (size_t)l * 512 * 512;
-    constexpr int IT_FU = (DM / 64) * (FF / 32), IT_FD = (FF / 64) * (DM / 32), IT_WA = (DM / 64) * (3584 / 32), IT_WB = (DM / 64) * (6656 / 32),
-                  IT_BR = (1536 / 64) * (DM / 32), IT_WO = (DM / 64) * (DM / 32), IT_GL = (512 / 64) * (512 / 32);
+    constexpr int IT_FU = (DM / 64) * (FF / 64), IT_FD = (FF / 64) * (DM / 64), IT_WA = (DM / 64) * (3584 / 64), IT_WB = (DM / 64) * (6656 / 64),
+                  IT_BR = (1536 / 64) * (DM / 64), IT_WO = (DM / 64) * (DM / 64), IT_GL = (512 / 64) * (512 / 64);
     constexpr int IT_TOTAL = 4 * IT_FU + 2 * IT_FD + IT_WA + IT_WB + IT_BR + IT_WO + IT_GL;
     for (int it = gw; it < IT_TOTAL; it += NGW) {
         int r = it;
@@ -460,25 +468,30 @@
     }
 }
 
+template <int W>
+__device__ __forceinline__ void pool_group(const bf16_t* Z, bf16_t* Y, int c00, int G) {
+    for (int idx = blockIdx.x * 512 + otid(); idx < T * 16; idx += G * 512) {
+        const int t = idx >> 4, c0 = c00 + (idx & 15) * 8, s = t & (SEQ - 1);
+        const int cnt = (s + 1) < W ? (s + 1) : W;
+        u32x4 v[W];
+#pragma unroll
+        for (int j = 0; j < W; ++j) { const int tj = (j < cnt) ? (t - j) : t; v[j] = *(const u32x4*)(Z + (size_t)tj * ZW + ZC_POOL + c0); }
+        float sum[8];
+#pragma unroll
+        for (int i = 0; i < 8; ++i) sum[i] = 0.f;
+#pragma unroll
+        for (int j = 0; j < W; ++j) { const float m = (j < cnt) ? 1.f : 0.f;
+            sum[0] += m * bflo(v[j].x); sum[1] += m * bfhi(v[j].x); sum[2] += m * bflo(v[j].y); sum[3] += m * bfhi(v[j].y);
+            sum[4] += m * bflo(v[j].z); sum[5] += m * bfhi(v[j].z); sum[6] += m * bflo(v[j].w); sum[7] += m * bfhi(v[j].w); }
+        const float inv = 1.f / (float)cnt;
+        u32x4 o; o.x = pk2(sum[0] * inv - bflo(v[0].x), sum[1] * inv - bfhi(v[0].x)); o.y = pk2(sum[2] * inv - bflo(v[0].y), sum[3] * inv - bfhi(v[0].y));
+        o.z = pk2(sum[4] * inv - bflo(v[0].z), sum[5] * inv - bfhi(v[0].z)); o.w = pk2(sum[6] * inv - bflo(v[0].w), sum[7] * inv - bfhi(v[0].w));
+        *(u32x4*)(Y + (size_t)t * DM + c0) = o;
+    }
+}
 __device__ __forceinline__ void phase_pool(const Args& a, int G) {
     const bf16_t* Z = (const bf16_t*)(a.ws + WS_Z); bf16_t* Y = (bf16_t*)(a.ws + WS_Y);
-    for (int idx = blockIdx.x * 512 + otid(); idx < T * 64; idx += G * 512) {
-        const int t = idx >> 6, c0 = (idx & 63) * 8, w = 2 << (c0 >> 7), s = t & (SEQ - 1);
-        const int cnt = (s + 1) < w ? (s + 1) : w;
-        float sum[8], x0[8];
-#pragma unroll
-        for (int i = 0; i < 8; ++i) sum[i] = 0.f;
-        for (int j = 0; j < cnt; ++j) {
-            const u32x4 v = *(const u32x4*)(Z + (size_t)(t - j) * ZW + ZC_POOL + c0);
-            const float f[8] = {bflo(v.x), bfhi(v.x), bflo(v.y), bfhi(v.y), bflo(v.z), bfhi(v.z), bflo(v.w), bfhi(v.w)};
-#pragma unroll
-            for (int i = 0; i < 8; ++i) { sum[i] += f[i]; if (j == 0) x0[i] = f[i]; }
-        }
-        const float inv = 1.f / (float)cnt;
-        u32x4 o; o.x = pk2(sum[0] * inv - x0[0], sum[1] * inv - x0[1]); o.y = pk2(sum[2] * inv - x0[2], sum[3] * inv - x0[3]);
-        o.z = pk2(sum[4] * inv - x0[4], sum[5] * inv - x0[5]); o.w = pk2(sum[6] * inv - x0[6], sum[7] * inv - x0[7]);
-        *(u32x4*)(Y + (size_t)t * DM + c0) = o;
-    }
+    pool_group<2>(Z, Y, 0, G); pool_group<4>(Z, Y, 128, G); pool_group<8>(Z, Y, 256, G); pool_group<16>(Z, Y, 384, G);
 }
 
 constexpr int OFF_BC = 0, OFF_QP = 32768, OFF_KP = 50176, OFF_OB = 0, OFF_QD = 67584, OFF_VT = 84992, OFF_PB = 121856, OFF_GL = 131072, OFF_TOT = 135168;
@@ -516,21 +529,37 @@
     __syncthreads();
 }
 
+__device__ __forceinline__ int tsw(int x, int j) { return x * PV + ((((j >> 3) ^ ((x >> 3) & 7)) << 3) | (j & 7)); }
+__device__ __forceinline__ int tsc(int x, int c) { return x * PV + ((c ^ ((x >> 3) & 7)) << 3); }
+__device__ __forceinline__ float bfe(const u32x4& v, int e) { const unsigned w = (e < 2) ? v.x : (e < 4) ? v.y : (e < 6) ? v.z : v.w; return (e & 1) ? bfhi(w) : bflo(w); }
+__device__ __forceinline__ unsigned short bfr(const u32x4& v, int e) { const unsigned w = (e < 2) ? v.x : (e < 4) ? v.y : (e < 6) ? v.z : v.w; return (unsigned short)((e & 1) ? (w >> 16) : (w & 0xffffu)); }
+
 __device__ __forceinline__ void gla_kv_unit(const Args& a, int l, unsigned char* lds, int unit) {
     const int tid = otid(), lane = tid & 63, wave = tid >> 6, r16 = lane & 15, quad = lane >> 4;
     const int bh = unit >> 6, n = unit & 63, b = bh >> 2, h = bh & 3, t0 = b * SEQ + n * 64;
     const bf16_t* Z = (const bf16_t*)(a.ws + WS_Z); bf16_t* KV = (bf16_t*)(a.ws + WS_KV); float* DEC = (float*)(a.ws + WS_DEC);
+    u32x4 kreg[2], vreg[4];
+#pragma unroll
+    for (int i = 0; i < 2; ++i) { const int p = tid + 512 * i; kreg[i] = *(const u32x4*)(Z + (size_t)(t0 + (p >> 4)) * ZW + ZC_K + h * 128 + (p & 15) * 8); }
+#pragma unroll
+    for (int i = 0; i < 4; ++i) { const int p = tid + 512 * i; vreg[i] = *(const u32x4*)(Z + (size_t)(t0 + (p >> 5)) * ZW + ZC_V + h * 256 + (p & 31) * 8); }
     gla_bc(a, l, lds, t0, h);
     const float* BC = (const float*)(lds + OFF_BC); bf16_t* KTl = (bf16_t*)(lds + OFF_QP); bf16_t* VT = (bf16_t*)(lds + OFF_VT);
-    {
-        const int d = tid & 127, jq = tid >> 7; const float bl = BC[63 * 128 + d];
-#pragma unroll 4
-        for (int jj = 0; jj < 16; ++jj) { const int j = jq * 16 + jj; const float kv = bf2f(Z[(size_t)(t0 + j) * ZW + ZC_K + h * 128 + d]);
-            KTl[d * PV + j] = (bf16_t)f2bf(kv * __expf(bl - BC[j * 128 + d])); }
-        if (jq == 0) DEC[(size_t)unit * 128 + d] = __expf(bl);
-        const int v = tid & 255, jh = tid >> 8;
-#pragma unroll 4
-        for (int jj = 0; jj < 32; ++jj) { const int j = jh * 32 + jj; VT[v * PV + j] = Z[(size_t)(t0 + j) * ZW + ZC_V + h * 256 + v]; }
+#pragma unroll
+    for (int i = 0; i < 2; ++i) {
+        const int p = tid + 512 * i, j = p >> 4, d0 = (p & 15) * 8;
+        const f32x4 bl0 = *(const f32x4*)(BC + 63 * 128 + d0), bl1 = *(const f32x4*)(BC + 63 * 128 + d0 + 4);
+        const f32x4 bc0 = *(const f32x4*)(BC + j * 128 + d0), bc1 = *(const f32x4*)(BC + j * 128 + d0 + 4);
+#pragma unroll
+        for (int e = 0; e < 8; ++e) { const float bl = e < 4 ? bl0[e & 3] : bl1[e & 3], bc = e < 4 ? bc0[e & 3] : bc1[e & 3];
+            KTl[tsw(d0 + e, j)] = (bf16_t)f2bf(bfe(kreg[i], e) * __expf(bl - bc)); }
+    }
+    if (tid < 128) DEC[(size_t)unit * 128 + tid] = __expf(BC[63 * 128 + tid]);
+#pragma unroll
+    for (int i = 0; i < 4; ++i) {
+        const int p = tid + 512 * i, j = p >> 5, v0 = (p & 31) * 8;
+#pragma unroll
+        for (int e = 0; e < 8; ++e) VT[tsw(v0 + e, j)] = bfr(vreg[i], e);
     }
     __syncthreads();
     f32x4 acc[8][2];
@@ -540,9 +569,9 @@
     for (int kb = 0; kb < 2; ++kb) {
         bf16x8 bf[2];
 #pragma unroll
-        for (int v2 = 0; v2 < 2; ++v2) bf[v2] = *(const bf16x8*)(VT + ((wave * 2 + v2) * 16 + r16) * PV + kb * 32 + quad * 8);
-#pragma unroll
-        for (int db = 0; db < 8; ++db) { const bf16x8 af = *(const bf16x8*)(KTl + (db * 16 + r16) * PV + kb * 32 + quad * 8);
+        for (int v2 = 0; v2 < 2; ++v2) bf[v2] = *(const bf16x8*)(VT + tsc((wave * 2 + v2) * 16 + r16, kb * 4 + quad));
+#pragma unroll
+        for (int db = 0; db < 8; ++db) { const bf16x8 af = *(const bf16x8*)(KTl + tsc(db * 16 + r16, kb * 4 + quad));
             acc[db][0] = mfma16(af, bf[0], acc[db][0]); acc[db][1] = mfma16(af, bf[1], acc[db][1]); }
     }
 #pragma unroll
@@ -573,20 +602,44 @@
     const int tid = otid(), lane = tid & 63, wave = tid >> 6, r16 = lane & 15, quad = lane >> 4;
     const int bh = unit >> 6, n = unit & 63, b = bh >> 2, h = bh & 3, t0 = b * SEQ + n * 64;
     const bf16_t* Z = (const bf16_t*)(a.ws + WS_Z); const bf16_t* KV = (const bf16_t*)(a.ws + WS_KV); bf16_t* Y = (bf16_t*)(a.ws + WS_Y);
+    u32x4 qreg[2], kreg[2], vreg[4];
+#pragma unroll
+    for (int i = 0; i < 2; ++i) { const int p = tid + 512 * i; const bf16_t* rp = Z + (size_t)(t0 + (p >> 4)) * ZW + h * 128 + (p & 15) * 8;
+        qreg[i] = *(const u32x4*)(rp + ZC_Q); kreg[i] = *(const u32x4*)(rp + ZC_K); }
+#pragma unroll
+    for (int i = 0; i < 4; ++i) { const int p = tid + 512 * i; vreg[i] = *(const u32x4*)(Z + (size_t)(t0 + (p >> 5)) * ZW + ZC_V + h * 256 + (p & 31) * 8); }
     gla_bc(a, l, lds, t0, h);
     const float* BC = (const float*)(lds + OFF_BC);
     bf16_t* QP = (bf16_t*)(lds + OFF_QP); bf16_t* KP = (bf16_t*)(lds + OFF_KP); bf16_t* QD = (bf16_t*)(lds + OFF_QD); bf16_t* VT = (bf16_t*)(lds + OFF_VT); bf16_t* PB = (bf16_t*)(lds + OFF_PB);
     float* OB = (float*)(lds + OFF_OB);
-    {
-        const int d = tid & 127, jq = tid >> 7; const float bm = BC[31 * 128 + d];
-#pragma unroll 4
-        for (int jj = 0; jj < 16; ++jj) { const int j = jq * 16 + jj; const float bcv = BC[j * 128 + d];
-            const float qv = bf2f(Z[(size_t)(t0 + j) * ZW + ZC_Q + h * 128 + d]) * 0.08838834764831845f, kv = bf2f(Z[(size_t)(t0 + j) * ZW + ZC_K + h * 128 + d]);
-            QP[j * PQ + d] = (bf16_t)f2bf(qv * __expf(bcv - bm)); KP[j * PQ + d] = (bf16_t)f2bf(kv * __expf(bm - bcv)); QD[j * PQ + d] = (bf16_t)f2bf(qv * __expf(bcv)); }
-        const int v = tid & 255, jh = tid >> 8;
-#pragma unroll 4
-        for (int jj = 0; jj < 32; ++jj) { const int j = jh * 32 + jj; VT[v * PV + j] = Z[(size_t)(t0 + j) * ZW + ZC_V + h * 256 + v]; }
-    }
+#pragma unroll
+    for (int i = 0; i < 2; ++i) {
+        const int p = tid + 512 * i, j = p >> 4, d0 = (p & 15) * 8;
+        const f32x4 bm0 = *(const f32x4*)(BC + 31 * 128 + d0), bm1 = *(const f32x4*)(BC + 31 * 128 + d0 + 4);
+        const f32x4 bc0 = *(const f32x4*)(BC + j * 128 + d0), bc1 = *(const f32x4*)(BC + j * 128 + d0 + 4);
+        float qp[8], kp[8], qd[8];
+#pragma unroll
+        for (int e = 0; e < 8; ++e) { const float bm = e < 4 ? bm0[e & 3] : bm1[e & 3], bc = e < 4 ? bc0[e & 3] : bc1[e & 3];
+            const float qv = bfe(qreg[i], e) * 0.08838834764831845f, kv = bfe(kreg[i], e);
+            qp[e] = qv * __expf(bc - bm); kp[e] = kv * __expf(bm - bc); qd[e] = qv * __expf(bc); }
+        u32x4 o; o.x = pk2(qp[0], qp[1]); o.y = pk2(qp[2], qp[3]); o.z = pk2(qp[4], qp[5]); o.w = pk2(qp[6], qp[7]); *(u32x4*)(QP + j * PQ + d0) = o;
+        o.x = pk2(kp[0], kp[1]); o.y = pk2(kp[2], kp[3]); o.z = pk2(kp[4], kp[5]); o.w = pk2(kp[6], kp[7]); *(u32x4*)(KP + j * PQ + d0) = o;
+        o.x = pk2(qd[0], qd[1]); o.y = pk2(qd[2], qd[3]); o.z = pk2(qd[4], qd[5]); o.w = pk2(qd[6], qd[7]); *(u32x4*)(QD + j * PQ + d0) = o;
+    }
+#pragma unroll
+    for (int i = 0; i < 4; ++i) {
+        const int p = tid + 512 * i, j = p >> 5, v0 = (p & 31) * 8;
+#pragma unroll
+        for (int e = 0; e < 8; ++e) VT[tsw(v0 + e, j)] = bfr(vreg[i], e);
+    }
+    bf16x8 bfk[4][2];
+#pragma unroll
+    for (int kb = 0; kb < 4; ++kb)
+#pragma unroll
+        for (int v2 = 0; v2 < 2; ++v2) bfk[kb][v2] = *(const bf16x8*)(KV + ((size_t)unit * 256 + (wave * 2 + v2) * 16 + r16) * 128 + kb * 32 + quad * 8);
+    u32x2 rv8[8];
+#pragma unroll
+    for (int rr = 0; rr < 8; ++rr) rv8[rr] = *(const u32x2*)(Z + (size_t)(t0 + wave * 8 + rr) * ZW + ZC_R + h * 256 + lane * 4);
     __syncthreads();
     {
         const int ib = wave >> 1;
@@ -610,19 +663,16 @@
     for (int kb = 0; kb < 2; ++kb) {
         bf16x8 bf[2];
 #pragma unroll
-        for (int v2 = 0; v2 < 2; ++v2) bf[v2] = *(const bf16x8*)(VT + ((wave * 2 + v2) * 16 + r16) * PV + kb * 32 + quad * 8);
+        for (int v2 = 0; v2 < 2; ++v2) bf[v2] = *(const bf16x8*)(VT + tsc((wave * 2 + v2) * 16 + r16, kb * 4 + quad));
 #pragma unroll
         for (int ib = 0; ib < 4; ++ib) { const bf16x8 af = *(const bf16x8*)(PB + (ib * 16 + r16) * PV + kb * 32 + quad * 8);
             acc[ib][0] = mfma16(af, bf[0], acc[ib][0]); acc[ib][1] = mfma16(af, bf[1], acc[ib][1]); }
     }
 #pragma unroll
     for (int kb = 0; kb < 4; ++kb) {
-        bf16x8 bf[2];
-#pragma unroll
-        for (int v2 = 0; v2 < 2; ++v2) bf[v2] = *(const bf16x8*)(KV + ((size_t)unit * 256 + (wave * 2 + v2) * 16 + r16) * 128 + kb * 32 + quad * 8);
 #pragma unroll
         for (int ib = 0; ib < 4; ++ib) { const bf16x8 af = *(const bf16x8*)(QD + (ib * 16 + r16) * PQ + kb * 32 + quad * 8);
-            acc[ib][0] = mfma16(af, bf[0], acc[ib][0]); acc[ib][1] = mfma16(af, bf[1], acc[ib][1]); }
+            acc[ib][0] = mfma16(af, bfk[kb][0], acc[ib][0]); acc[ib][1] = mfma16(af, bfk[kb][1], acc[ib][1]); }
     }
 #pragma unroll
     for (int ib = 0; ib < 4; ++ib)
@@ -634,13 +684,13 @@
     {
         const float* gn = a.in[I_GNORM] + (size_t)l * 1024 + h * 256 + lane * 4;
         const f32x4 gain = *(const f32x4*)gn;
-#pragma unroll 2
+#pragma unroll
         for (int rr = 0; rr < 8; ++rr) {
             const int i = wave * 8 + rr;
             const f32x4 v = *(const f32x4*)(OB + i * POB + lane * 4);
             const float ss = wave_sum(v[0] * v[0] + v[1] * v[1] + v[2] * v[2] + v[3] * v[3]);
             const float rinv = rsqrtf(ss * (1.f / 256.f) + EPS);
-            const u32x2 rv = *(const u32x2*)(Z + (size_t)(t0 + i) * ZW + ZC_R + h * 256 + lane * 4);
+            const u32x2 rv = rv8[rr];
             const float r0 = bflo(rv.x), r1 = bfhi(rv.x), r2 = bflo(rv.y), r3 = bfhi(rv.y);
             u32x2 o; o.x = pk2(v[0] * rinv * gain[0] * r0 * sigmoid_f(r0), v[1] * rinv * gain[1] * r1 * sigmoid_f(r1));
             o.y = pk2(v[2] * rinv * gain[2] * r2 * sigmoid_f(r2), v[3] * rinv * gain[3] * r3 * sigmoid_f(r3));
@@ -698,19 +748,21 @@
 #pragma unroll
         for (int k = 0; k < 4; ++k) acc[i][k] = (f32x4){0.f, 0.f, 0.f, 0.f};
     const int kbn = cb * 2 + 2;
-    for (int kb = 0; kb < kbn; ++kb) {
-        const int jp = kb * 2 + jo;
-        bf16x8 af[2];
-#pragma unroll
-        for (int rk = 0; rk < 2; ++rk) af[rk] = *(const bf16x8*)(Z + (size_t)((wave * 32 + rk * 16 + r16) * 64 + jp) * ZW + ZC_S + g * 16 + ch);
-#pragma unroll
-        for (int nb = 0; nb < 4; ++nb) {
-            const int sp = cb * 4 + nb, dl = sp - jp;
-            if (kb * 2 > sp) continue;
-            bf16x8 bf = (bf16x8){0, 0, 0, 0, 0, 0, 0, 0};
-            if (dl >= 0) bf = *(const bf16x8*)(KT + ((size_t)(g * 64 + dl) * 16 + r16) * 16 + ch);
-            acc[0][nb] = mfma16(af[0], bf, acc[0][nb]); acc[1][nb] = mfma16(af[1], bf, acc[1][nb]);
-        }
+    const bf16x8 zero8 = (bf16x8){0, 0, 0, 0, 0, 0, 0, 0};
+    for (int kb0 = 0; kb0 < kbn; kb0 += 2) {
+        bf16x8 af[2][2], bf[2][4];
+#pragma unroll
+        for (int u = 0; u < 2; ++u) {
+            const int kb = kb0 + u, jp = kb * 2 + jo; const bool on = kb < kbn;
+#pragma unroll
+            for (int rk = 0; rk < 2; ++rk) af[u][rk] = on ? *(const bf16x8*)(Z + (size_t)((wave * 32 + rk * 16 + r16) * 64 + jp) * ZW + ZC_S + g * 16 + ch) : zero8;
+#pragma unroll
+            for (int nb = 0; nb < 4; ++nb) { const int dl = cb * 4 + nb - jp; bf[u][nb] = (on && dl >= 0) ? *(const bf16x8*)(KT + ((size_t)(g * 64 + dl) * 16 + r16) * 16 + ch) : zero8; }
+        }
+#pragma unroll
+        for (int u = 0; u < 2; ++u)
+#pragma unroll
+            for (int nb = 0; nb < 4; ++nb) { acc[0][nb] = mfma16(af[u][0], bf[u][nb], acc[0][nb]); acc[1][nb] = mfma16(af[u][1], bf[u][nb], acc[1][nb]); }
     }
 #pragma unroll
     for (int kb = 0; kb < 4; ++kb) {
@@ -809,7 +861,7 @@
 __global__ void __launch_bounds__(512, 2) mega_fwd(Args a) {
     extern __shared__ __attribute__((aligned(16))) unsigned char lds[];
     cg::grid_group grid = cg::this_grid();
-    const int G = gridDim.x;
+    constexpr int G = 256;
     unsigned char* ws = a.ws;
     LAS unsigned char* ldsl = (LAS unsigned char*)lds;
     unsigned long long* rssb = (unsigned long long*)(ws + WS_RSS);
@@ -914,7 +966,8 @@
         hipOccupancyMaxActiveBlocksPerMultiprocessor(&per_cu, (const void*)mega_fwd, 512, LDS_BYTES);
         if (per_cu < 1) per_cu = 1;
         if (per_cu > 1) per_cu = 1;
-        grid = cus * per_cu;
+        grid = 256;
+        if (cus * per_cu < 256) { fprintf(stderr, "kernel_launch: needs 256 co-resident workgroups (have %d x %d)\n", cus, per_cu); grid = -1; return; }
         (void)hipGetLastError();
     }
     if (grid < 0) return;
```

New measurement: 7.266 ms. 7.0% less time.
